# Kernel tuning notes

Hardware: AMD Instinct MI355X
Metric: run time of the kernel (lower is better)

Reference implementation:

```python
"""Hybrid decoder layer with parallel head groups (Hymba-style integration).

One sandwich-normed mixer sub-layer per layer. A single combined input projection
of the pre-normed residual feeds three head groups that run side by side:
  * native sparse attention (compressed / gathered top-k selected / sliding window
    branches, each with its own K/V, combined by sigmoid gates), partial rotary;
  * multi-scale retention in chunkwise-recurrent form (RetNet), own rotary + decay;
  * cross-attention into 256 fixed memory tokens.
Each group output is multiplied by a SiLU gate path of the group's width (Mamba-style
widening, no separate MLP), the groups are concatenated and sent through one output
projection, RMS-normed again and added to the residual.

Inputs : x (BATCH, SEQ, D_MODEL) f32, mem (BATCH, 256, D_MODEL) f32,
         positions (BATCH, SEQ) int32, per-layer weights stacked over DEPTH.
Output : (BATCH, SEQ, D_MODEL)
"""
import jax, jax.numpy as jnp
from jax import lax
import numpy as np

D_MODEL = 1024
BATCH = 16
SEQ = 2048
DEPTH = 1

MEM_LEN = 256
EPS = 1e-6

NSA_HEADS = 8
NSA_KV_GROUPS = 2
NSA_HEAD_DIM = 128
CMP_BLOCK = 32
CMP_STRIDE = 16
CMP_HIDDEN = 256
SEL_BLOCK = 64
N_SELECT = 16
WINDOW = 512
Q_BLOCK = 128
ROPE_THETA = 500000.0
ROT_DIM = NSA_HEAD_DIM // 4

RET_HEADS = 4
RET_QK_DIM = 64
RET_V_DIM = 128
RET_CHUNK = 128
RET_THETA = 10000.0

MEM_HEADS = 4
MEM_HEAD_DIM = 128

NSA_WIDTH = NSA_HEADS * NSA_HEAD_DIM
RET_WIDTH = RET_HEADS * RET_V_DIM
MEM_WIDTH = MEM_HEADS * MEM_HEAD_DIM
MIX_WIDTH = NSA_WIDTH + RET_WIDTH + MEM_WIDTH
NSA_KV_WIDTH = NSA_KV_GROUPS * NSA_HEAD_DIM
IN_SPLITS = (NSA_WIDTH, 3 * 2 * NSA_KV_WIDTH, 3 * NSA_HEADS, RET_HEADS * RET_QK_DIM,
             RET_HEADS * RET_QK_DIM, RET_WIDTH, MEM_WIDTH, MIX_WIDTH)
IN_WIDTH = 6168


def rms_norm(x, g):
    xf = x.astype(jnp.float32)
    y = xf * lax.rsqrt(jnp.mean(xf * xf, axis=-1, keepdims=True) + EPS)
    return (y * g.astype(jnp.float32)).astype(x.dtype)


def rotary(x, pos, rot_dim, theta):
    """Rotate the first rot_dim dims of x (..., T, dh) (half-split pairing); pos broadcasts to (..., T)."""
    half = rot_dim // 2
    inv_freq = theta ** (-jnp.arange(half, dtype=jnp.float32) / half)
    ang = pos.astype(jnp.float32)[..., None] * inv_freq
    cos, sin = jnp.cos(ang), jnp.sin(ang)
    x1 = x[..., :half].astype(jnp.float32)
    x2 = x[..., half:rot_dim].astype(jnp.float32)
    out = jnp.concatenate([x1 * cos - x2 * sin, x1 * sin + x2 * cos,
                           x[..., rot_dim:].astype(jnp.float32)], axis=-1)
    return out.astype(x.dtype)


def masked_softmax(s, mask):
    """Softmax over the last axis in float32; fully masked rows give zeros."""
    s = jnp.where(mask, s.astype(jnp.float32), -jnp.inf)
    m = jnp.max(s, axis=-1, keepdims=True)
    m = jnp.where(jnp.isfinite(m), m, 0.0)
    p = jnp.exp(s - m)
    return p / jnp.maximum(jnp.sum(p, axis=-1, keepdims=True), 1e-30)


def compress_blocks(k, pos_emb, w1, w2):
    """NSA compression phi: overlapping blocks (length CMP_BLOCK, stride CMP_STRIDE) +
    intra-block position embedding -> 2-layer MLP -> one key/value per block.
    k: (B, G, T, dh) -> (B, G, N_CMP, dh)"""
    B, G, T, dh = k.shape
    n_cmp = (T - CMP_BLOCK) // CMP_STRIDE + 1
    idx = np.arange(n_cmp)[:, None] * CMP_STRIDE + np.arange(CMP_BLOCK)[None, :]
    blocks = k[:, :, idx] + pos_emb.astype(k.dtype)
    h = jax.nn.gelu(blocks.reshape(B, G, n_cmp, CMP_BLOCK * dh) @ w1)
    return h @ w2


def nsa_heads(q, k_cmp, v_cmp, k_slc, v_slc, k_win, v_win, gates,
              cmp_pos_k, cmp_w1_k, cmp_w2_k, cmp_pos_v, cmp_w1_v, cmp_w2_v):
    """q: (B, G, R, T, dh); k_*/v_*: (B, G, T, dh); gates: (B, T, 3, H). Returns (B, T, H*dh)."""
    B, G, R, T, dh = q.shape
    scale = dh ** -0.5
    t = np.arange(T)

    n_cmp = (T - CMP_BLOCK) // CMP_STRIDE + 1
    cmp_start = np.arange(n_cmp) * CMP_STRIDE
    kc = compress_blocks(k_cmp, cmp_pos_k, cmp_w1_k, cmp_w2_k)
    vc = compress_blocks(v_cmp, cmp_pos_v, cmp_w1_v, cmp_w2_v)
    s = jnp.einsum('bgrtd,bgnd->bgrtn', q, kc) * scale
    p_cmp = masked_softmax(s, (cmp_start + CMP_BLOCK - 1)[None, :] <= t[:, None])
    o_cmp = jnp.einsum('bgrtn,bgnd->bgrtd', p_cmp.astype(vc.dtype), vc)

    n_sb = T // SEL_BLOCK
    sel_start = np.arange(n_sb) * SEL_BLOCK
    overlap = np.clip(np.minimum(cmp_start[:, None] + CMP_BLOCK, sel_start[None, :] + SEL_BLOCK)
                      - np.maximum(cmp_start[:, None], sel_start[None, :]), 0, None)
    overlap = jnp.asarray(overlap.astype(np.float32) / CMP_BLOCK)
    imp = jnp.einsum('bgrtn,nj->bgtj', p_cmp, overlap)
    blk = np.arange(n_sb)[None, :]
    cur = (t // SEL_BLOCK)[:, None]
    forced = (blk == 0) | (blk == cur) | (blk == cur - 1)
    valid = blk * SEL_BLOCK <= t[:, None]
    imp = jnp.where(forced, jnp.inf, jnp.where(valid, imp, -jnp.inf))
    n_sel = min(N_SELECT, n_sb)
    _, sel_idx = lax.top_k(imp, n_sel)

    kb_slc = k_slc.reshape(B, G, n_sb, SEL_BLOCK, dh)
    vb_slc = v_slc.reshape(B, G, n_sb, SEL_BLOCK, dh)
    k_win_pad = jnp.pad(k_win, ((0, 0), (0, 0), (WINDOW, 0), (0, 0)))
    v_win_pad = jnp.pad(v_win, ((0, 0), (0, 0), (WINDOW, 0), (0, 0)))
    nqb = T // Q_BLOCK
    gather = jax.vmap(lambda kg, ig: kg[ig])

    def one_block(item):
        b = item // nqb
        t0 = (item % nqb) * Q_BLOCK
        qb = lax.dynamic_slice_in_dim(q[b], t0, Q_BLOCK, axis=2)
        tq = t0 + jnp.arange(Q_BLOCK)
        idx = lax.dynamic_slice_in_dim(sel_idx[b], t0, Q_BLOCK, axis=1)
        ks = gather(kb_slc[b], idx).reshape(G, Q_BLOCK, n_sel * SEL_BLOCK, dh)
        vs = gather(vb_slc[b], idx).reshape(G, Q_BLOCK, n_sel * SEL_BLOCK, dh)
        kpos = (idx[..., None] * SEL_BLOCK + jnp.arange(SEL_BLOCK)).reshape(G, Q_BLOCK, -1)
        s_sl = jnp.einsum('grqd,gqkd->grqk', qb, ks) * scale
        p_sl = masked_softmax(s_sl, (kpos <= tq[None, :, None])[:, None])
        o_sl = jnp.einsum('grqk,gqkd->grqd', p_sl.astype(vs.dtype), vs)
        kw = lax.dynamic_slice_in_dim(k_win_pad[b], t0, Q_BLOCK + WINDOW, axis=1)
        vw = lax.dynamic_slice_in_dim(v_win_pad[b], t0, Q_BLOCK + WINDOW, axis=1)
        kwpos = t0 - WINDOW + jnp.arange(Q_BLOCK + WINDOW)
        rel = tq[:, None] - kwpos[None, :]
        mask_w = (rel >= 0) & (rel < WINDOW) & (kwpos[None, :] >= 0)
        s_w = jnp.einsum('grqd,gkd->grqk', qb, kw) * scale
        p_w = masked_softmax(s_w, mask_w)
        o_w = jnp.einsum('grqk,gkd->grqd', p_w.astype(vw.dtype), vw)
        return o_sl, o_w

    o_slc, o_win = lax.map(one_block, jnp.arange(B * nqb))

    def unblock(o):
        return o.reshape(B, nqb, G, R, Q_BLOCK, dh).transpose(0, 2, 3, 1, 4, 5).reshape(B, G, R, T, dh)

    o_slc, o_win = unblock(o_slc), unblock(o_win)
    g = gates.reshape(B, T, 3, G, R).transpose(2, 0, 3, 4, 1)[..., None]
    o = g[0] * o_cmp + g[1] * o_slc + g[2] * o_win
    return o.transpose(0, 3, 1, 2, 4).reshape(B, T, G * R * dh)


def retention_heads(q, k, v, pos, gn_gain):
    """Multi-scale retention, chunkwise recurrent. q,k: (B, H, T, dk), v: (B, H, T, dv)."""
    B, H, T, dk = q.shape
    dv = v.shape[-1]
    q = rotary(q, pos, dk, RET_THETA)
    k = rotary(k, pos, dk, RET_THETA) * (dk ** -0.5)
    log_gamma = jnp.log1p(-(2.0 ** (-5.0 - jnp.arange(H, dtype=jnp.float32))))
    C = RET_CHUNK
    n = jnp.arange(C, dtype=jnp.float32)
    diff = n[:, None] - n[None, :]
    decay = jnp.where(diff >= 0, jnp.exp(log_gamma[:, None, None] * jnp.maximum(diff, 0.0)), 0.0)
    xi = jnp.exp(log_gamma[:, None] * (n + 1.0))[..., None]
    zeta = jnp.exp(log_gamma[:, None] * (C - 1.0 - n))[..., None]
    gamma_c = jnp.exp(log_gamma * C)[:, None, None]
    nc = T // C

    def to_chunks(a):
        return a.reshape(B, H, nc, C, a.shape[-1]).transpose(2, 0, 1, 3, 4)

    def step(state, inp):
        qc, kc, vc = inp
        inner = jnp.einsum('bhnd,bhmd->bhnm', qc, kc) * decay
        out = (jnp.einsum('bhnm,bhme->bhne', inner, vc)
               + jnp.einsum('bhnd,bhde->bhne', qc, state) * xi)
        state = state * gamma_c + jnp.einsum('bhmd,bhme->bhde', kc * zeta, vc)
        return state, out

    state0 = jnp.zeros((B, H, dk, dv), jnp.float32)
    _, o = lax.scan(step, state0, (to_chunks(q), to_chunks(k), to_chunks(v)))
    o = o.transpose(1, 0, 3, 2, 4).reshape(B, T, H, dv).astype(jnp.float32)
    mu = jnp.mean(o, axis=-1, keepdims=True)
    var = jnp.mean(jnp.square(o - mu), axis=-1, keepdims=True)
    o = ((o - mu) * lax.rsqrt(var + EPS)).reshape(B, T, H * dv) * gn_gain.astype(jnp.float32)
    return o.astype(v.dtype)


def memory_heads(qm, mem_n, w_mem_kv):
    """Cross-attention into memory tokens. qm: (B, T, MEM_HEADS, dh), mem_n: (B, M, D)."""
    B, M, _ = mem_n.shape
    kv = (mem_n @ w_mem_kv).reshape(B, M, 2, MEM_HEADS, MEM_HEAD_DIM)
    km, vm = kv[:, :, 0], kv[:, :, 1]
    s = jnp.einsum('bthd,bmhd->bhtm', qm, km) * (MEM_HEAD_DIM ** -0.5)
    p = jax.nn.softmax(s.astype(jnp.float32), axis=-1)
    o = jnp.einsum('bhtm,bmhd->bthd', p.astype(vm.dtype), vm)
    return o.reshape(B, qm.shape[1], MEM_WIDTH)


def hybrid_layer(x, mem, positions, norm_pre, w_in, cmp_pos_k, cmp_w1_k, cmp_w2_k,
                 cmp_pos_v, cmp_w1_v, cmp_w2_v, ret_gn, mem_norm, w_mem_kv, w_out, norm_post):
    B, T, _ = x.shape
    h = rms_norm(x, norm_pre)
    z = h @ w_in
    q_nsa, kv_nsa, g_nsa, q_ret, k_ret, v_ret, q_mem, gate = jnp.split(
        z, list(np.cumsum(IN_SPLITS)[:-1]), axis=-1)

    R = NSA_HEADS // NSA_KV_GROUPS
    q_nsa = q_nsa.reshape(B, T, NSA_KV_GROUPS, R, NSA_HEAD_DIM).transpose(0, 2, 3, 1, 4)
    q_nsa = rotary(q_nsa, positions[:, None, None, :], ROT_DIM, ROPE_THETA)
    kvn = kv_nsa.reshape(B, T, 3, 2, NSA_KV_GROUPS, NSA_HEAD_DIM).transpose(2, 3, 0, 4, 1, 5)
    kpos = positions[:, None, :]
    k_cmp = rotary(kvn[0, 0], kpos, ROT_DIM, ROPE_THETA)
    k_slc = rotary(kvn[1, 0], kpos, ROT_DIM, ROPE_THETA)
    k_win = rotary(kvn[2, 0], kpos, ROT_DIM, ROPE_THETA)
    gates = jax.nn.sigmoid(g_nsa).reshape(B, T, 3, NSA_HEADS)
    o_nsa = nsa_heads(q_nsa, k_cmp, kvn[0, 1], k_slc, kvn[1, 1], k_win, kvn[2, 1], gates,
                      cmp_pos_k, cmp_w1_k, cmp_w2_k, cmp_pos_v, cmp_w1_v, cmp_w2_v)

    q_ret = q_ret.reshape(B, T, RET_HEADS, RET_QK_DIM).transpose(0, 2, 1, 3)
    k_ret = k_ret.reshape(B, T, RET_HEADS, RET_QK_DIM).transpose(0, 2, 1, 3)
    v_ret = v_ret.reshape(B, T, RET_HEADS, RET_V_DIM).transpose(0, 2, 1, 3)
    o_ret = retention_heads(q_ret, k_ret, v_ret, positions[:, None, :], ret_gn)

    o_mem = memory_heads(q_mem.reshape(B, T, MEM_HEADS, MEM_HEAD_DIM), rms_norm(mem, mem_norm), w_mem_kv)

    mixed = jnp.concatenate([o_nsa, o_ret, o_mem], axis=-1) * jax.nn.silu(gate)
    y = mixed @ w_out
    return x + rms_norm(y, norm_post)


def setup_inputs(seed: int = 0) -> dict:
    key = jax.random.key(seed)
    ks = jax.random.split(key, 20)
    f32 = jnp.float32

    def w(k, shape, fan_in):
        return jax.random.normal(k, shape, f32) * (fan_in ** -0.5)

    def gain(k, shape):
        return 1.0 + 0.05 * jax.random.normal(k, shape, f32)

    x = jax.random.normal(ks[0], (BATCH, SEQ, D_MODEL), f32)
    mem = jax.random.normal(ks[1], (BATCH, MEM_LEN, D_MODEL), f32)
    offsets = jax.random.randint(ks[2], (BATCH, 1), 0, 1024, dtype=jnp.int32)
    positions = (offsets + jnp.arange(SEQ, dtype=jnp.int32)[None, :]).astype(jnp.int32)
    L = DEPTH
    return {
        "x": x,
        "mem": mem,
        "positions": positions,
        "norm_pre": gain(ks[3], (L, D_MODEL)),
        "w_in": w(ks[4], (L, D_MODEL, IN_WIDTH), D_MODEL),
        "cmp_pos_k": 0.1 * jax.random.normal(ks[5], (L, CMP_BLOCK, NSA_HEAD_DIM), f32),
        "cmp_w1_k": w(ks[6], (L, CMP_BLOCK * NSA_HEAD_DIM, CMP_HIDDEN), CMP_BLOCK * NSA_HEAD_DIM),
        "cmp_w2_k": w(ks[7], (L, CMP_HIDDEN, NSA_HEAD_DIM), CMP_HIDDEN),
        "cmp_pos_v": 0.1 * jax.random.normal(ks[8], (L, CMP_BLOCK, NSA_HEAD_DIM), f32),
        "cmp_w1_v": w(ks[9], (L, CMP_BLOCK * NSA_HEAD_DIM, CMP_HIDDEN), CMP_BLOCK * NSA_HEAD_DIM),
        "cmp_w2_v": w(ks[10], (L, CMP_HIDDEN, NSA_HEAD_DIM), CMP_HIDDEN),
        "ret_gn": gain(ks[11], (L, RET_WIDTH)),
        "mem_norm": gain(ks[12], (L, D_MODEL)),
        "w_mem_kv": w(ks[13], (L, D_MODEL, 2 * MEM_WIDTH), D_MODEL),
        "w_out": w(ks[14], (L, MIX_WIDTH, D_MODEL), MIX_WIDTH),
        "norm_post": gain(ks[15], (L, D_MODEL)),
    }


def reference(x, mem, positions, norm_pre, w_in, cmp_pos_k, cmp_w1_k, cmp_w2_k,
              cmp_pos_v, cmp_w1_v, cmp_w2_v, ret_gn, mem_norm, w_mem_kv, w_out, norm_post):
    for layer in range(DEPTH):
        x = hybrid_layer(x, mem, positions, norm_pre[layer], w_in[layer],
                         cmp_pos_k[layer], cmp_w1_k[layer], cmp_w2_k[layer],
                         cmp_pos_v[layer], cmp_w1_v[layer], cmp_w2_v[layer],
                         ret_gn[layer], mem_norm[layer], w_mem_kv[layer],
                         w_out[layer], norm_post[layer])
    return x
```

## Files before the change

### kernel.hip

```cpp
#include <hip/hip_runtime.h>
#include <hip/hip_cooperative_groups.h>
#include <cstdio>
#include <cstdint>
namespace cg = cooperative_groups;

#ifndef MEGA
#define MEGA 1
#endif
#ifndef PROBE_DUP
#define PROBE_DUP -1
#endif
#ifndef PROBE_ATT
#define PROBE_ATT 1
#endif

typedef _Float16 f16;
typedef _Float16 f16x8 __attribute__((ext_vector_type(8)));
typedef _Float16 f16x4 __attribute__((ext_vector_type(4)));
typedef float f32x16 __attribute__((ext_vector_type(16)));
typedef float f32x4 __attribute__((ext_vector_type(4)));
#define DI __device__ __forceinline__
#define MFMA(a, b, c) __builtin_amdgcn_mfma_f32_32x32x16_f16((a), (b), (c), 0, 0, 0)
#define SBAR() __builtin_amdgcn_sched_barrier(0)
#define LAS __attribute__((address_space(3)))

constexpr int NB = 16, NT = 2048, DM = 1024, NTOK = NB * NT, ZW = 6144;
constexpr int ZC_QN = 0, ZC_KV = 1024, ZC_QR = 2560, ZC_KR = 2816, ZC_VR = 3072, ZC_QM = 3584, ZC_GATE = 4096;
constexpr float QSCALE = 0.08838834764831845f * 1.4426950408889634f;
constexpr float THR = 8.f;
constexpr float NEG = -1e30f;

constexpr size_t al256(size_t x) { return (x + 255) / 256 * 256; }
constexpr size_t WS_Z = 0;
constexpr size_t WS_GATES = WS_Z + (size_t)NTOK * ZW * 2;
constexpr size_t WS_WINT = WS_GATES + (size_t)NTOK * 24 * 4;
constexpr size_t WS_WOUTT = WS_WINT + al256((size_t)6168 * 1024 * 2);
constexpr size_t WS_WMEMT = WS_WOUTT + (size_t)1024 * 2048 * 2;
constexpr size_t WS_W1T = WS_WMEMT + (size_t)1024 * 1024 * 2;
constexpr size_t WS_W2T = WS_W1T + (size_t)2 * 256 * 4096 * 2;
constexpr size_t WS_MEMN = WS_W2T + (size_t)2 * 128 * 256 * 2;
constexpr size_t WS_KVM = WS_MEMN + (size_t)4096 * 1024 * 2;
constexpr size_t WS_ROT = WS_KVM + (size_t)4096 * 1024 * 2;
constexpr size_t WS_PB1 = WS_ROT + (size_t)NTOK * 48 * 2 * 4;
constexpr size_t WS_HID = WS_PB1 + (size_t)2 * 16 * 256 * 4;
constexpr size_t WS_KC = WS_HID + (size_t)2 * 4096 * 256 * 2;
constexpr size_t WS_PSS = WS_KC + (size_t)2 * 4096 * 128 * 2;
constexpr size_t WS_CTR = WS_PSS + (size_t)NTOK * 16 * 4;
constexpr size_t WS_BAR = WS_CTR + 4096;
constexpr size_t WS_Y = WS_BAR + 16384;
constexpr size_t WS_END = WS_Y + (size_t)NTOK * 1024 * 2;

constexpr int LDS_IMG = 8 * 128 * 144;
constexpr int LDS_BYTES = LDS_IMG + 64;

struct Params {
  const float* x; const float* mem; const int* pos; const float* norm_pre; const float* w_in;
  const float* cpk; const float* w1k; const float* w2k; const float* cpv; const float* w1v; const float* w2v;
  const float* ret_gn; const float* mem_norm; const float* w_mem_kv; const float* w_out; const float* norm_post;
  float* out; char* ws;
  int dry;
  int pad_;
};

DI int crow(int r, int h) { return (r & 3) + 8 * (r >> 2) + 4 * h; }
DI unsigned swz128(int r, int c) { return (unsigned)(r * 128 + ((c ^ ((r >> 1) & 7)) << 4)); }
DI unsigned off_a(int row, int ch) { return (unsigned)(2048 * (row >> 3) + 512 * (ch >> 2) + 64 * (row & 7) + 16 * ((ch & 3) ^ ((row >> 2) & 3))); }
DI float xhalf_max(float v) { auto rr = __builtin_amdgcn_permlane32_swap(__float_as_uint(v), __float_as_uint(v), false, false); return fmaxf(__uint_as_float(rr[0]), __uint_as_float(rr[1])); }
DI float xhalf_sum(float v) { auto rr = __builtin_amdgcn_permlane32_swap(__float_as_uint(v), __float_as_uint(v), false, false); return __uint_as_float(rr[0]) + __uint_as_float(rr[1]); }
DI float fexp2(float x) { return __builtin_amdgcn_exp2f(x); }
DI float sigmoidf_(float x) { return __builtin_amdgcn_rcpf(1.f + __expf(-x)); }
DI float siluf_(float x) { return x * __builtin_amdgcn_rcpf(1.f + __expf(-x)); }
DI float gelu_tanh(float x) { float u = 0.7978845608028654f * (x + 0.044715f * x * x * x); float e = __expf(2.f * u); float t = 1.f - 2.f / (e + 1.f); return 0.5f * x * (1.f + t); }
template <int OFF> DI f16x4 tr_read(unsigned addr) { f16x4 r; asm volatile("ds_read_b64_tr_b16 %0, %1 offset:%2" : "=&v"(r) : "v"(addr), "i"(OFF) : "memory"); return r; }

struct TrU { const float* src; f16* dst; int N, ldd, k0, n0, remap; };
DI void tr_decode(const Params& p, int u, TrU& t) {
  char* ws = p.ws;
  int kt, nt; t.remap = 0;
  if (u < 1552) { t.src = p.w_in; t.N = 6168; t.dst = (f16*)(ws + WS_WINT); t.ldd = 1024; kt = u / 97; nt = u - kt * 97; t.remap = 1; }
  else if (u < 2064) { u -= 1552; t.src = p.w_out; t.N = 1024; t.dst = (f16*)(ws + WS_WOUTT); t.ldd = 2048; kt = u >> 4; nt = u & 15; }
  else if (u < 2320) { u -= 2064; t.src = p.w_mem_kv; t.N = 1024; t.dst = (f16*)(ws + WS_WMEMT); t.ldd = 1024; kt = u >> 4; nt = u & 15; }
  else if (u < 2832) { u -= 2320; const int kv = u >> 8, v = u & 255; t.src = kv ? p.w1v : p.w1k; t.N = 256; t.dst = (f16*)(ws + WS_W1T) + (size_t)kv * 256 * 4096; t.ldd = 4096; kt = v >> 2; nt = v & 3; }
  else { u -= 2832; const int kv = u >> 3, v = u & 7; t.src = kv ? p.w2v : p.w2k; t.N = 128; t.dst = (f16*)(ws + WS_W2T) + (size_t)kv * 128 * 256; t.ldd = 256; kt = v >> 1; nt = v & 1; }
  t.k0 = kt * 64; t.n0 = nt * 64;
}
DI void tr_load(const TrU& t, float (&v)[8], int tid) {
#pragma unroll
  for (int i = 0; i < 8; ++i) { const int e = tid + 512 * i, kk = e >> 6, nn = e & 63; const int n = min(t.n0 + nn, t.N - 1); v[i] = t.src[(size_t)(t.k0 + kk) * t.N + n]; }
}
constexpr int N_TR_UNITS = 2848;

#define MFMA16(a, b, c) __builtin_amdgcn_mfma_f32_16x16x32_f16((a), (b), (c), 0, 0, 0)
DI void phase_prep(const Params& p, char* smem) {
  const int tid = threadIdx.x, lane = tid & 63, wid = tid >> 6;
  const int G = gridDim.x;
  char* ws = p.ws;
  if (blockIdx.x == 0 && tid < 128) ((unsigned*)(ws + WS_CTR))[tid] = 0u;
  {
    LAS unsigned char* lds_ = (LAS unsigned char*)smem;
    {
      float wv[48];
#pragma unroll
      for (int i = 0; i < 48; ++i) { const int e = tid + 512 * i, k = e / 24, n = e - 24 * k; wv[i] = p.w_in[(size_t)k * 6168 + 2560 + n]; }
#pragma unroll
      for (int i = 0; i < 48; ++i) { const int e = tid + 512 * i, k = e / 24, n = e - 24 * k; *(LAS f16*)(lds_ + 32768 + n * 2064 + k * 2) = (f16)wv[i]; }
    }
    for (int e = tid; e < 8 * 1032; e += 512) { const int n = 24 + e / 1032, k = e % 1032; *(LAS f16*)(lds_ + 32768 + n * 2064 + k * 2) = (f16)0.f; }
    __syncthreads();
  }
  {
    float* tile = (float*)smem;
    int u = blockIdx.x; TrU t; float v[8];
    if (u < N_TR_UNITS) { tr_decode(p, u, t); tr_load(t, v, tid); }
    while (u < N_TR_UNITS) {
#pragma unroll
      for (int i = 0; i < 8; ++i) { const int e = tid + 512 * i; tile[(e >> 6) * 65 + (e & 63)] = v[i]; }
      __syncthreads();
      TrU tn = t; const int un = u + G;
      if (un < N_TR_UNITS) { tr_decode(p, un, tn); tr_load(tn, v, tid); }
#pragma unroll
      for (int i = 0; i < 4; ++i) {
        const int e = tid + 512 * i, nn = e >> 5, kk = (e & 31) * 2; const int n = t.n0 + nn;
        if (n < t.N) {
          int nd = n;
          if (t.remap) nd = (n < 2560) ? n : ((n < 2584) ? (6144 + n - 2560) : (n - 24));
          typedef _Float16 h2 __attribute__((ext_vector_type(2)));
          h2 w; w[0] = (f16)tile[kk * 65 + nn]; w[1] = (f16)tile[(kk + 1) * 65 + nn];
          *(h2*)(t.dst + (size_t)nd * t.ldd + t.k0 + kk) = w;
        }
      }
      __syncthreads();
      t = tn; u = un;
    }
  }
  f16* H = (f16*)p.out; f16* MEMN = (f16*)(ws + WS_MEMN);
#define RMS_ROW(V, DST) do { float ss_ = 0.f; \
      _Pragma("unroll") for (int i = 0; i < 4; ++i) ss_ += V[i][0] * V[i][0] + V[i][1] * V[i][1] + V[i][2] * V[i][2] + V[i][3] * V[i][3]; \
      _Pragma("unroll") for (int o = 32; o >= 1; o >>= 1) ss_ += __shfl_xor(ss_, o); \
      const float rstd_ = rsqrtf(ss_ * (1.f / 1024.f) + 1e-6f); \
      _Pragma("unroll") for (int i = 0; i < 4; ++i) { f16x4 o4; o4[0] = (f16)(V[i][0] * rstd_ * gn[i][0]); o4[1] = (f16)(V[i][1] * rstd_ * gn[i][1]); o4[2] = (f16)(V[i][2] * rstd_ * gn[i][2]); o4[3] = (f16)(V[i][3] * rstd_ * gn[i][3]); \
        *(f16x4*)((DST) + i * 256 + lane * 4) = o4; } } while (0)
#define RMS_LOAD(V, SRC) do { _Pragma("unroll") for (int i = 0; i < 4; ++i) V[i] = *(const f32x4*)((SRC) + i * 256 + lane * 4); } while (0)
  {
    f32x4 gn[4];
#pragma unroll
    for (int i = 0; i < 4; ++i) gn[i] = *(const f32x4*)(p.norm_pre + i * 256 + lane * 4);
    f32x4 va[4], vb[4], na[4], nb[4];
    float* GATES = (float*)(ws + WS_GATES);
    LAS unsigned char* lds_ = (LAS unsigned char*)smem;
    const int fr = lane & 15, fq = lane >> 4;
    for (int gi = blockIdx.x; gi < NTOK / 128; gi += G) {
      const int rowbase = 128 * gi + 16 * wid;
      { const float* s0 = p.x + (size_t)rowbase * 1024; RMS_LOAD(va, s0); RMS_LOAD(vb, s0 + 1024); }
#define RMS_STEP(CA, CB, NA, NB, j_) do { \
        if ((j_) + 1 < 8) { const float* s0 = p.x + (size_t)(rowbase + 2 * ((j_) + 1)) * 1024; RMS_LOAD(NA, s0); RMS_LOAD(NB, s0 + 1024); } \
        f16* d0 = H + (size_t)(rowbase + 2 * (j_)) * 1024; \
        RMS_ROW(CA, d0); RMS_ROW(CB, d0 + 1024); } while (0)
#pragma unroll 1
      for (int j = 0; j < 8; j += 2) { RMS_STEP(va, vb, na, nb, j); RMS_STEP(na, nb, va, vb, j + 1); }
#undef RMS_STEP
      asm volatile("s_waitcnt vmcnt(0)" ::: "memory");
      const f16* hrow = H + (size_t)(rowbase + fr) * 1024 + 8 * fq;
      f32x4 g0 = {0.f, 0.f, 0.f, 0.f}, g1 = {0.f, 0.f, 0.f, 0.f};
#pragma unroll 1
      for (int k0 = 0; k0 < 32; k0 += 16) {
        f16x8 af[16];
#pragma unroll
        for (int k = 0; k < 16; ++k) af[k] = *(const f16x8*)(hrow + 32 * (k0 + k));
#pragma unroll
        for (int k = 0; k < 16; ++k) {
          const f16x8 b0 = *(const LAS f16x8*)(lds_ + 32768 + fr * 2064 + (32 * (k0 + k) + 8 * fq) * 2);
          const f16x8 b1 = *(const LAS f16x8*)(lds_ + 32768 + (16 + fr) * 2064 + (32 * (k0 + k) + 8 * fq) * 2);
          g0 = MFMA16(b0, af[k], g0); g1 = MFMA16(b1, af[k], g1);
        }
      }
      float* gp = GATES + (size_t)(rowbase + fr) * 24 + 4 * fq;
#pragma unroll
      for (int j = 0; j < 4; ++j) { g0[j] = sigmoidf_(g0[j]); g1[j] = sigmoidf_(g1[j]); }
      *(f32x4*)gp = g0;
      if (fq < 2) *(f32x4*)(gp + 16) = g1;
    }
  }
  {
    f32x4 gn[4];
#pragma unroll
    for (int i = 0; i < 4; ++i) gn[i] = *(const f32x4*)(p.mem_norm + i * 256 + lane * 4);
    for (int u = blockIdx.x; u < 4096 / 8; u += G) {
      f32x4 va[4]; const int row = u * 8 + wid;
      RMS_LOAD(va, p.mem + (size_t)row * 1024);
      RMS_ROW(va, MEMN + (size_t)row * 1024);
    }
  }
#undef RMS_ROW
#undef RMS_LOAD
  float* ROT = (float*)(ws + WS_ROT);
  for (int e = blockIdx.x * 512 + tid; e < NTOK * 48; e += G * 512) {
    int tok = e / 48, f = e - tok * 48;
    float invf;
    if (f < 16) invf = exp2f(-((float)f / 16.f) * 18.931568569324174f);
    else invf = exp2f(-((float)(f - 16) / 32.f) * 13.287712379549449f);
    const float ang = (float)p.pos[tok] * invf;
    float sn, cs; sincosf(ang, &sn, &cs);
    ROT[(size_t)e * 2] = cs; ROT[(size_t)e * 2 + 1] = sn;
  }
  float* PB1 = (float*)(ws + WS_PB1);
  for (int u = G - 1 - (int)blockIdx.x; u < 32; u += G) {
    const int kv = u >> 4, ch = u & 15; const float* w1 = kv ? p.w1v : p.w1k; const float* cp = kv ? p.cpv : p.cpk;
    const int i0 = ch * 256 + wid * 32;
    f32x4 acc = {0.f, 0.f, 0.f, 0.f};
#pragma unroll 16
    for (int i = 0; i < 32; ++i) { const float c = cp[i0 + i]; const f32x4 w = *(const f32x4*)(w1 + (size_t)(i0 + i) * 256 + lane * 4); acc[0] += c * w[0]; acc[1] += c * w[1]; acc[2] += c * w[2]; acc[3] += c * w[3]; }
    float* red = (float*)smem;
    *(f32x4*)(red + wid * 256 + lane * 4) = acc;
    __syncthreads();
    if (tid < 256) { float sacc = 0.f;
#pragma unroll
      for (int w = 0; w < 8; ++w) sacc += red[w * 256 + tid];
      PB1[(kv * 16 + ch) * 256 + tid] = sacc; }
    __syncthreads();
  }
}

template <class KA, class KB>
DI void gemm_core(f32x16 (&acc)[4][2], const char* baseA, long strideA, unsigned voffA, const char* baseB, long strideB, unsigned voffB,
                  KA koffA, KB koffB, int nk, char* smem) {
  int tid_ = threadIdx.x; asm volatile("" : "+v"(tid_)); const int tid = tid_, lane = tid & 63, wid = tid >> 6, wm = wid >> 2, wn = wid & 3;
  const int lr = tid >> 3, lc = tid & 7;
  const unsigned so = swz128(lr, lc);
  f16x8 ra[4], rb[4], sa[4], sb[4];
#define GLOAD(RA, RB, kt) do { const char* a_ = baseA + koffA(kt) * 2; const char* b_ = baseB + koffB(kt) * 2; \
    RA[0] = *(const f16x8*)(a_ + (size_t)voffA); RA[1] = *(const f16x8*)(a_ + strideA + (size_t)voffA); RA[2] = *(const f16x8*)(a_ + 2 * strideA + (size_t)voffA); RA[3] = *(const f16x8*)(a_ + 3 * strideA + (size_t)voffA); \
    RB[0] = *(const f16x8*)(b_ + (size_t)voffB); RB[1] = *(const f16x8*)(b_ + strideB + (size_t)voffB); RB[2] = *(const f16x8*)(b_ + 2 * strideB + (size_t)voffB); RB[3] = *(const f16x8*)(b_ + 3 * strideB + (size_t)voffB); } while (0)
#define LSTORE(RA, RB, st) do { char* b_ = smem + (st) * 65536 + so; \
    *(f16x8*)(b_) = RA[0]; *(f16x8*)(b_ + 8192) = RA[1]; *(f16x8*)(b_ + 16384) = RA[2]; *(f16x8*)(b_ + 24576) = RA[3]; \
    *(f16x8*)(b_ + 32768) = RB[0]; *(f16x8*)(b_ + 32768 + 8192) = RB[1]; *(f16x8*)(b_ + 32768 + 16384) = RB[2]; *(f16x8*)(b_ + 32768 + 24576) = RB[3]; } while (0)
  const int l31 = lane & 31, h = lane >> 5, xx = (l31 >> 1) & 7;
  const unsigned fbase = l31 * 128;
  unsigned cx[4];
#pragma unroll
  for (int s = 0; s < 4; ++s) cx[s] = (unsigned)(((2 * s + h) ^ xx) << 4);
#define COMPUTE(kt) do { \
      const char* A = smem + ((kt) & 1) * 65536 + (128 * wm) * 128 + fbase; \
      const char* Bm = smem + ((kt) & 1) * 65536 + 32768 + (64 * wn) * 128 + fbase; \
      _Pragma("unroll") for (int s = 0; s < 4; ++s) { \
        f16x8 hf[4], wf[2]; \
        _Pragma("unroll") for (int i = 0; i < 4; ++i) hf[i] = *(const f16x8*)(A + i * 4096 + cx[s]); \
        _Pragma("unroll") for (int j = 0; j < 2; ++j) wf[j] = *(const f16x8*)(Bm + j * 4096 + cx[s]); \
        _Pragma("unroll") for (int i = 0; i < 4; ++i) _Pragma("unroll") for (int j = 0; j < 2; ++j) acc[i][j] = MFMA(wf[j], hf[i], acc[i][j]); \
      } } while (0)
  GLOAD(ra, rb, 0); GLOAD(sa, sb, 1);
  LSTORE(ra, rb, 0); __syncthreads();
  for (int kt = 0; kt < nk; kt += 2) {
    if (kt + 2 < nk) GLOAD(ra, rb, kt + 2);
    COMPUTE(kt);
    LSTORE(sa, sb, 1);
    __syncthreads();
    if (kt + 3 < nk) GLOAD(sa, sb, kt + 3);
    COMPUTE(kt + 1);
    if (kt + 2 < nk) LSTORE(ra, rb, 0);
    __syncthreads();
  }
#undef GLOAD
#undef LSTORE
#undef COMPUTE
}

template <class XF>
DI void store_tile_f16(const f32x16 (&acc)[4][2], f16* dst, long ld, char* smem, bool active, XF xf) {
  int tid_ = threadIdx.x; asm volatile("" : "+v"(tid_)); const int tid = tid_, lane = tid & 63, wid = tid >> 6, wm = wid >> 2, wn = wid & 3, l31 = lane & 31, h = lane >> 5;
  char* img = smem + wid * (128 * 144);
#pragma unroll
  for (int i = 0; i < 4; ++i)
#pragma unroll
    for (int j = 0; j < 2; ++j)
#pragma unroll
      for (int g = 0; g < 4; ++g) {
        f16x4 v; v[0] = (f16)acc[i][j][4 * g]; v[1] = (f16)acc[i][j][4 * g + 1]; v[2] = (f16)acc[i][j][4 * g + 2]; v[3] = (f16)acc[i][j][4 * g + 3];
        *(f16x4*)(img + (32 * i + l31) * 144 + (32 * j + 8 * g + 4 * h) * 2) = v;
      }
  __syncthreads();
  if (active) {
    f16* d = dst + (long)(128 * wm) * ld + 64 * wn;
#pragma unroll 2
    for (int it = 0; it < 16; ++it) {
      const int row = it * 8 + (lane >> 3), ch = lane & 7;
      const char* rowp = img + row * 144;
      f16x8 v = *(const f16x8*)(rowp + ch * 16);
      v = xf(v, rowp, 128 * wm + row, wn, ch);
      *(f16x8*)(d + (long)row * ld + ch * 8) = v;
    }
  }
  __syncthreads();
}
struct XfNone { DI f16x8 operator()(f16x8 v, const char*, int, int, int) const { return v; } };
struct XfGelu { DI f16x8 operator()(f16x8 v, const char*, int, int, int) const { f16x8 r;
#pragma unroll
  for (int e = 0; e < 8; ++e) r[e] = (f16)gelu_tanh((float)v[e]);
  return r; } };
struct XfZ {
  int seg; const float* rot;
  DI f16x8 operator()(f16x8 v, const char* rowp, int trow, int wn, int ch) const {
    f16x8 r = v;
    if (seg == 6) {
#pragma unroll
      for (int e = 0; e < 8; ++e) r[e] = (f16)siluf_((float)v[e]);
    } else if (seg == 0 || seg == 1) {
      float sc = (seg == 0) ? QSCALE : 1.f;
      if (((wn & 1) == 0) && ch < 4) {
        const f16x8 pv = *(const f16x8*)(rowp + (ch ^ 2) * 16);
        const float* rp = rot + (size_t)trow * 96 + 16 * (ch & 1);
        const bool first = ch < 2;
#pragma unroll
        for (int e2 = 0; e2 < 4; ++e2) {
          const f32x4 cs = *(const f32x4*)(rp + 4 * e2);
#pragma unroll
          for (int q = 0; q < 2; ++q) {
            const int e = 2 * e2 + q; const float c = cs[2 * q], sn = cs[2 * q + 1];
            const float x1 = first ? (float)v[e] : (float)pv[e], x2 = first ? (float)pv[e] : (float)v[e];
            r[e] = (f16)((first ? (x1 * c - x2 * sn) : (x1 * sn + x2 * c)) * sc);
          }
        }
      } else {
#pragma unroll
        for (int e = 0; e < 8; ++e) r[e] = (f16)((float)v[e] * sc);
      }
    } else if (seg == 3 || seg == 4) {
      const float sc = (seg == 4) ? 0.125f : 1.f;
      const f16x8 pv = *(const f16x8*)(rowp + (ch ^ 4) * 16);
      const float* rp = rot + (size_t)trow * 96 + 32 + 16 * (ch & 3);
      const bool first = ch < 4;
#pragma unroll
      for (int e2 = 0; e2 < 4; ++e2) {
        const f32x4 cs = *(const f32x4*)(rp + 4 * e2);
#pragma unroll
        for (int q = 0; q < 2; ++q) {
          const int e = 2 * e2 + q; const float c = cs[2 * q], sn = cs[2 * q + 1];
          const float x1 = first ? (float)v[e] : (float)pv[e], x2 = first ? (float)pv[e] : (float)v[e];
          r[e] = (f16)((first ? (x1 * c - x2 * sn) : (x1 * sn + x2 * c)) * sc);
        }
      }
    } else if (seg == 5) {
#pragma unroll
      for (int e = 0; e < 8; ++e) r[e] = (f16)((float)v[e] * QSCALE);
    }
    return r;
  }
};

struct KStd { DI long operator()(int kt) const { return (long)kt * 64; } };
struct KCmp { DI long operator()(int kt) const { return (long)(kt >> 1) * ZW + (kt & 1) * 64; } };

DI void zero_acc(f32x16 (&acc)[4][2]) {
#pragma unroll
  for (int i = 0; i < 4; ++i)
#pragma unroll
    for (int j = 0; j < 2; ++j)
#pragma unroll
      for (int r = 0; r < 16; ++r) acc[i][j][r] = 0.f;
}


constexpr int HTB = 128 * 64 * 2;
DI int lds_byte(int r, int c) { const int st = (r >> 4) * 2 + (c >> 5), rr = r & 15, cc = c & 31, ob = rr * 64 + cc * 2; return st * 1024 + (ob ^ (((ob >> 9) & 1) << 5)); }
DI void stage_rc(int b, int& R, int& C) { const int st = b / 1024, sb = b % 1024, swz = sb ^ (((sb >> 9) & 1) << 5); R = (st >> 1) * 16 + swz / 64; C = (st & 1) * 32 + (swz % 64) / 2; }
DI int perm32(int rho) { const int n = rho >> 4, i = rho & 15; return 8 * (i >> 2) + 4 * n + (i & 3); }
DI int brow_of(int bmode, int h, int R) {
  return bmode == 0 ? 128 * h + R : (bmode == 1 ? 128 * h + (R & ~31) + perm32(R & 31) : 64 * (R >> 5) + 32 * h + perm32(R & 31));
}
struct GUnit { const char* A; const char* B; int bmode, seg, pm, pn; };

template <class Sched, class Epi>
DI void gemm_stream(LAS unsigned char* lds, int K, long lda, long ldb, const Sched& S, const Epi& E) {
  int tid_ = threadIdx.x; asm volatile("" : "+v"(tid_));
  const int tid = tid_ & 511, wid = __builtin_amdgcn_readfirstlane(tid >> 6), lane = tid & 63, wr = wid >> 2, wc = wid & 3, fr = lane & 15, fq = lane >> 4;
  const int nt = K / 64;
  unsigned voffA[2], voffB0[2], voffB1[2];
#pragma unroll
  for (int i = 0; i < 2; ++i) { int R_, C_; stage_rc(tid * 16 + i * 8192, R_, C_); voffA[i] = (unsigned)(R_ * lda + C_ * 2); }
  const size_t kstep = 128, hstepA = (size_t)128 * lda;
  const unsigned ldsw = (unsigned)wid * 1024u;
  const int aoff = lds_byte(wr * 64 + fr, fq * 8), boff = lds_byte(wc * 32 + fr, fq * 8);
#define GS_SA(b, h) (((b) * 2 + (h)) * HTB)
#define GS_SB(b, h) ((4 + (b) * 2 + (h)) * HTB)
#define GS_STAGE(bufoff, gbase, voff) do { _Pragma("unroll") for (int _i = 0; _i < 2; ++_i) \
    __builtin_amdgcn_global_load_lds((const unsigned*)((const char*)(gbase) + (voff)[_i]), (LAS unsigned*)(lds + (bufoff) + ldsw + _i * 8192), 16, 0, 0); } while (0)
#define GS_LDA(dst, b, h) do { _Pragma("unroll") for (int m = 0; m < 4; ++m) _Pragma("unroll") for (int k = 0; k < 2; ++k) dst[m][k] = *(const LAS f16x8*)(lds + GS_SA(b, h) + aoff + m * 2048 + k * 1024); } while (0)
#define GS_LDB(dst, b, h) do { _Pragma("unroll") for (int n = 0; n < 2; ++n) _Pragma("unroll") for (int k = 0; k < 2; ++k) dst[n][k] = *(const LAS f16x8*)(lds + GS_SB(b, h) + boff + n * 2048 + k * 1024); } while (0)
#define GS_MMA(ai, bj, At, Bt) do { __builtin_amdgcn_s_setprio(1); _Pragma("unroll") for (int m = 0; m < 4; ++m) _Pragma("unroll") for (int n = 0; n < 2; ++n) _Pragma("unroll") for (int k = 0; k < 2; ++k) \
    acc[ai][bj][m][n] = MFMA16(Bt[n][k], At[m][k], acc[ai][bj][m][n]); __builtin_amdgcn_s_setprio(0); } while (0)
#define GS_WAIT_V(n) asm volatile("s_waitcnt vmcnt(" #n ")" ::: "memory")
#define GS_WAIT_L(n) asm volatile("s_waitcnt lgkmcnt(" #n ")" ::: "memory")
#define GS_BAR __builtin_amdgcn_s_barrier()
#define GS_SCHED __builtin_amdgcn_sched_barrier(0)
#define GS_SETB(mode) do { int tq_ = threadIdx.x; asm volatile("" : "+v"(tq_)); _Pragma("unroll") for (int _i = 0; _i < 2; ++_i) { int R_, C_; stage_rc(tq_ * 16 + _i * 8192, R_, C_); \
    voffB0[_i] = (unsigned)(brow_of(mode, 0, R_) * ldb + C_ * 2); voffB1[_i] = (unsigned)(brow_of(mode, 1, R_) * ldb + C_ * 2); } } while (0)
  GUnit cur, nxt; int ui = 0;
  if (!S.next(0, cur)) return;
  f32x4 acc[2][2][4][2];
#pragma unroll
  for (int a = 0; a < 2; ++a)
#pragma unroll
    for (int b = 0; b < 2; ++b)
#pragma unroll
      for (int m = 0; m < 4; ++m)
#pragma unroll
        for (int n = 0; n < 2; ++n) acc[a][b][m][n] = (f32x4){0.f, 0.f, 0.f, 0.f};
  f16x8 At[4][2], B0[2][2], B1[2][2];
  const char* cA = cur.A; const char* cB = cur.B;
  GS_SETB(cur.bmode);
  GS_STAGE(GS_SB(0, 0), cB, voffB0); GS_STAGE(GS_SA(0, 0), cA, voffA); GS_STAGE(GS_SB(0, 1), cB, voffB1); GS_STAGE(GS_SA(0, 1), cA + hstepA, voffA);
  if (wr == 1) GS_BAR;
  GS_WAIT_V(4); GS_BAR;
  GS_STAGE(GS_SB(1, 0), cB + kstep, voffB0); GS_STAGE(GS_SA(1, 0), cA + kstep, voffA); GS_STAGE(GS_SB(1, 1), cB + kstep, voffB1);
  GS_WAIT_V(6); GS_BAR;
  for (;;) {
    const bool has_next = S.next(ui + 1, nxt);
    const char* nA = has_next ? nxt.A : cA; const char* nB = has_next ? nxt.B : cB;
    for (int t = 0; t < nt; t += 2) {
      const bool last = (t == nt - 2);
      const char* a1 = cA + (size_t)(t + 1) * kstep;
      const char* a2 = last ? nA : cA + (size_t)(t + 2) * kstep; const char* b2 = last ? nB : cB + (size_t)(t + 2) * kstep;
      const char* a3 = a2 + kstep; const char* b3 = b2 + kstep;
      if (last && has_next) GS_SETB(nxt.bmode);
      GS_LDB(B0, 0, 0); GS_SCHED; GS_LDA(At, 0, 0); GS_STAGE(GS_SA(1, 1), a1 + hstepA, voffA);
      GS_WAIT_L(8); GS_BAR; GS_WAIT_L(0); GS_MMA(0, 0, At, B0); GS_BAR; GS_SCHED;
      GS_LDB(B1, 0, 1); GS_STAGE(GS_SB(0, 0), b2, voffB0);
      GS_BAR; GS_WAIT_L(0); GS_MMA(0, 1, At, B1); GS_BAR;
      GS_LDA(At, 0, 1); GS_STAGE(GS_SA(0, 0), a2, voffA);
      GS_BAR; GS_WAIT_L(0); GS_MMA(1, 0, At, B0); GS_BAR; GS_SCHED;
      GS_STAGE(GS_SB(0, 1), b2, voffB1);
      GS_WAIT_V(6); GS_BAR; GS_MMA(1, 1, At, B1); GS_BAR;
      GS_LDB(B0, 1, 0); GS_SCHED; GS_LDA(At, 1, 0); GS_STAGE(GS_SA(0, 1), a2 + hstepA, voffA);
      GS_WAIT_L(8); GS_BAR; GS_WAIT_L(0); GS_MMA(0, 0, At, B0); GS_BAR; GS_SCHED;
      GS_LDB(B1, 1, 1); GS_STAGE(GS_SB(1, 0), b3, voffB0);
      GS_BAR; GS_WAIT_L(0); GS_MMA(0, 1, At, B1); GS_BAR;
      GS_LDA(At, 1, 1); GS_STAGE(GS_SA(1, 0), a3, voffA);
      GS_BAR; GS_WAIT_L(0); GS_MMA(1, 0, At, B0); GS_BAR; GS_SCHED;
      GS_STAGE(GS_SB(1, 1), b3, voffB1);
      GS_WAIT_V(6); GS_BAR; GS_MMA(1, 1, At, B1); GS_BAR;
    }
    E(acc, cur, wr, wc, fr, fq);
    if (!has_next) break;
#pragma unroll
    for (int a = 0; a < 2; ++a)
#pragma unroll
      for (int b = 0; b < 2; ++b)
#pragma unroll
        for (int m = 0; m < 4; ++m)
#pragma unroll
          for (int n = 0; n < 2; ++n) acc[a][b][m][n] = (f32x4){0.f, 0.f, 0.f, 0.f};
    cur = nxt; cA = nA; cB = nB; ++ui;
  }
  GS_WAIT_V(0);
  if (wr == 0) GS_BAR;
  GS_BAR;
#undef GS_SA
#undef GS_SB
#undef GS_STAGE
#undef GS_LDA
#undef GS_LDB
#undef GS_MMA
#undef GS_WAIT_V
#undef GS_WAIT_L
#undef GS_BAR
#undef GS_SCHED
#undef GS_SETB
}

struct Sched1 {
  const char* H; const char* W; const char* MEMN; const char* WMEM; int b, G;
  DI bool next(int i, GUnit& u) const {
    int kind, mt, nt;
    if (G == 256) {
      if (i < 12) { const int xcd = b & 7, l = b >> 3; const int st = i * 8 + xcd; const int mg = st / 3, ng = st % 3; kind = 0; mt = mg * 4 + (l & 3); nt = ng * 8 + (l >> 2); }
      else return false;
    } else {
      const int L = i * G + b;
      if (L < 3072) { kind = 0; mt = L / 24; nt = L % 24; }
      else return false;
    }
    u.pm = mt; u.pn = nt;
    if (kind == 1) { u.A = MEMN + (size_t)mt * 256 * 2048; u.B = WMEM + (size_t)nt * 256 * 2048; u.seg = 8; u.bmode = 1; return true; }
    int seg = 2;
    if (nt == 4 || nt == 6 || nt == 8) seg = 1;     else if (nt == 10) seg = 3; else if (nt == 11) seg = 4;
    else if (nt == 14 || nt == 15) seg = 5; else if (nt >= 16 && nt < 24) seg = 6; else if (nt == 24) seg = 7;
    u.seg = seg; u.bmode = (seg <= 1) ? 0 : ((seg == 3 || seg == 4) ? 2 : 1);
    u.A = H + (size_t)mt * 256 * 2048; u.B = W + (size_t)(nt < 24 ? nt * 256 : 6144) * 2048;
    return true;
  }
};
DI unsigned pk2(float a, float b) { typedef _Float16 h2 __attribute__((ext_vector_type(2))); h2 v; v[0] = (f16)a; v[1] = (f16)b; return __builtin_bit_cast(unsigned, v); }
struct Epi1 {
  f16* Z; f16* KVM; float* GATES; const float* ROT;
  DI void operator()(const f32x4 (&acc)[2][2][4][2], const GUnit& u, int wr, int wc, int fr, int fq) const {
    typedef unsigned u32x4_ __attribute__((ext_vector_type(4)));
    typedef unsigned u32x2_ __attribute__((ext_vector_type(2)));
    const int seg = u.seg;
    const int row0 = u.pm * 256 + wr * 64 + fr;
    if (seg == 7) {
      if (wc == 0 && fq < 3) {
#pragma unroll
        for (int ai = 0; ai < 2; ++ai)
#pragma unroll
          for (int m = 0; m < 4; ++m) {
            float* gp = GATES + (size_t)(row0 + ai * 128 + m * 16) * 24 + 8 * fq;
            f32x4 v0 = acc[ai][0][m][0], v1 = acc[ai][0][m][1];
#pragma unroll
            for (int j = 0; j < 4; ++j) { v0[j] = sigmoidf_(v0[j]); v1[j] = sigmoidf_(v1[j]); }
            *(f32x4*)gp = v0; *(f32x4*)(gp + 4) = v1;
          }
      }
      return;
    }
    if (seg == 0 || seg == 1) {
      const float sc = (seg == 0) ? QSCALE : 1.f;
      if (wc == 0) {
#pragma unroll
        for (int ai = 0; ai < 2; ++ai) {
          f32x4 ca[4], cb[4];
#pragma unroll
          for (int m = 0; m < 4; ++m) { const float* rp = ROT + (size_t)(row0 + ai * 128 + m * 16) * 96 + 8 * fq; ca[m] = *(const f32x4*)rp; cb[m] = *(const f32x4*)(rp + 4); }
#pragma unroll
          for (int m = 0; m < 4; ++m) {
            f16* zp = Z + (size_t)(row0 + ai * 128 + m * 16) * ZW + u.pn * 256 + 4 * fq;
            const float cs[4] = {ca[m][0], ca[m][2], cb[m][0], cb[m][2]}, sn[4] = {ca[m][1], ca[m][3], cb[m][1], cb[m][3]};
#pragma unroll
            for (int bj = 0; bj < 2; ++bj) {
              const f32x4 x1 = acc[ai][bj][m][0], x2 = acc[ai][bj][m][1];
              f32x4 o1, o2;
#pragma unroll
              for (int j = 0; j < 4; ++j) { o1[j] = (x1[j] * cs[j] - x2[j] * sn[j]) * sc; o2[j] = (x1[j] * sn[j] + x2[j] * cs[j]) * sc; }
              u32x2_ w1, w2; w1.x = pk2(o1[0], o1[1]); w1.y = pk2(o1[2], o1[3]); w2.x = pk2(o2[0], o2[1]); w2.y = pk2(o2[2], o2[3]);
              __builtin_nontemporal_store(w1, (u32x2_*)(zp + bj * 128)); __builtin_nontemporal_store(w2, (u32x2_*)(zp + bj * 128 + 16));
            }
          }
        }
      } else {
#pragma unroll
        for (int ai = 0; ai < 2; ++ai)
#pragma unroll
          for (int m = 0; m < 4; ++m) {
            f16* zp = Z + (size_t)(row0 + ai * 128 + m * 16) * ZW + u.pn * 256 + 32 * wc + 4 * fq;
#pragma unroll
            for (int bj = 0; bj < 2; ++bj) {
              const f32x4 x1 = acc[ai][bj][m][0] * sc, x2 = acc[ai][bj][m][1] * sc;
              u32x2_ w1, w2; w1.x = pk2(x1[0], x1[1]); w1.y = pk2(x1[2], x1[3]); w2.x = pk2(x2[0], x2[1]); w2.y = pk2(x2[2], x2[3]);
              __builtin_nontemporal_store(w1, (u32x2_*)(zp + bj * 128)); __builtin_nontemporal_store(w2, (u32x2_*)(zp + bj * 128 + 16));
            }
          }
      }
      return;
    }
    if (seg == 3 || seg == 4) {
      const float sc = (seg == 4) ? 0.125f : 1.f;
#pragma unroll
      for (int ai = 0; ai < 2; ++ai) {
        f32x4 tt[4][4];
#pragma unroll
        for (int m = 0; m < 4; ++m) {
          const float* rp = ROT + (size_t)(row0 + ai * 128 + m * 16) * 96 + 32 + 16 * fq;
          tt[m][0] = *(const f32x4*)rp; tt[m][1] = *(const f32x4*)(rp + 4); tt[m][2] = *(const f32x4*)(rp + 8); tt[m][3] = *(const f32x4*)(rp + 12);
        }
#pragma unroll
        for (int m = 0; m < 4; ++m) {
          f16* zp = Z + (size_t)(row0 + ai * 128 + m * 16) * ZW + u.pn * 256 + 64 * wc + 8 * fq;
          const f32x4 t0 = tt[m][0], t1 = tt[m][1], t2 = tt[m][2], t3 = tt[m][3];
          const float cs[8] = {t0[0], t0[2], t1[0], t1[2], t2[0], t2[2], t3[0], t3[2]}, sn[8] = {t0[1], t0[3], t1[1], t1[3], t2[1], t2[3], t3[1], t3[3]};
          float lo[8], hi[8];
#pragma unroll
          for (int n = 0; n < 2; ++n)
#pragma unroll
            for (int j = 0; j < 4; ++j) { const int e = 4 * n + j; const float x1 = acc[ai][0][m][n][j], x2 = acc[ai][1][m][n][j]; lo[e] = (x1 * cs[e] - x2 * sn[e]) * sc; hi[e] = (x1 * sn[e] + x2 * cs[e]) * sc; }
          u32x4_ wl, wh; wl.x = pk2(lo[0], lo[1]); wl.y = pk2(lo[2], lo[3]); wl.z = pk2(lo[4], lo[5]); wl.w = pk2(lo[6], lo[7]);
          wh.x = pk2(hi[0], hi[1]); wh.y = pk2(hi[2], hi[3]); wh.z = pk2(hi[4], hi[5]); wh.w = pk2(hi[6], hi[7]);
          __builtin_nontemporal_store(wl, (u32x4_*)zp); __builtin_nontemporal_store(wh, (u32x4_*)(zp + 32));
        }
      }
      return;
    }
    f16* base = (seg == 8) ? KVM : Z; const long ld = (seg == 8) ? 1024 : ZW;
#pragma unroll
    for (int ai = 0; ai < 2; ++ai)
#pragma unroll
      for (int m = 0; m < 4; ++m) {
        f16* zp = base + (size_t)(row0 + ai * 128 + m * 16) * ld + u.pn * 256 + 32 * wc + 8 * fq;
#pragma unroll
        for (int bj = 0; bj < 2; ++bj) {
          f32x4 v0 = acc[ai][bj][m][0], v1 = acc[ai][bj][m][1];
          if (seg == 5) { v0 *= QSCALE; v1 *= QSCALE; }
          u32x4_ w; w.x = pk2(v0[0], v0[1]); w.y = pk2(v0[2], v0[3]); w.z = pk2(v1[0], v1[1]); w.w = pk2(v1[2], v1[3]);
          __builtin_nontemporal_store(w, (u32x4_*)(zp + bj * 128));
        }
      }
  }
};
DI void phase_gemm1(const Params& p, char* smem) {
  Sched1 S; S.H = (const char*)p.out; S.W = p.ws + WS_WINT; S.MEMN = p.ws + WS_MEMN; S.WMEM = p.ws + WS_WMEMT; S.b = blockIdx.x; S.G = gridDim.x;
  Epi1 E; E.Z = (f16*)(p.ws + WS_Z); E.KVM = (f16*)(p.ws + WS_KVM); E.GATES = (float*)(p.ws + WS_GATES); E.ROT = (const float*)(p.ws + WS_ROT);
  gemm_stream((LAS unsigned char*)smem, 1024, 2048, 2048, S, E);
}

struct SchedOne {
  const char* A; const char* B; int pm, pn;
  DI bool next(int i, GUnit& u) const { if (i != 0) return false; u.A = A; u.B = B; u.pm = pm; u.pn = pn; u.seg = 8; u.bmode = 1; return true; }
};
DI void memkv_unit(const Params& p, int mt, int nt, char* smem) {
  SchedOne S; S.A = p.ws + WS_MEMN + (size_t)mt * 256 * 2048; S.B = p.ws + WS_WMEMT + (size_t)nt * 256 * 2048; S.pm = mt; S.pn = nt;
  Epi1 E; E.Z = (f16*)(p.ws + WS_Z); E.KVM = (f16*)(p.ws + WS_KVM); E.GATES = (float*)(p.ws + WS_GATES); E.ROT = (const float*)(p.ws + WS_ROT);
  gemm_stream((LAS unsigned char*)smem, 1024, 2048, 2048, S, E);
}

struct Sched2 {
  const char* A; const char* W; int b, G;
  DI bool next(int i, GUnit& u) const {
    int mt, nt;
    if (G == 256) { if (i >= 2) return false; const int xcd = b & 7, l = b >> 3; const int st = i * 8 + xcd; mt = st * 8 + (l & 7); nt = l >> 3; }
    else { const int L = i * G + b; if (L >= 512) return false; mt = L >> 2; nt = L & 3; }
    u.pm = mt; u.pn = nt; u.seg = 0; u.bmode = 1;
    u.A = A + (size_t)mt * 256 * ZW * 2; u.B = W + (size_t)nt * 256 * 4096;
    return true;
  }
};
struct Epi2 {
  f16* Y; float* PSS;
  DI void operator()(const f32x4 (&acc)[2][2][4][2], const GUnit& u, int wr, int wc, int fr, int fq) const {
    typedef unsigned u32x4_ __attribute__((ext_vector_type(4)));
    const int row0 = u.pm * 256 + wr * 64 + fr, col0 = u.pn * 256 + wc * 32 + 8 * fq;
#pragma unroll
    for (int ai = 0; ai < 2; ++ai)
#pragma unroll
      for (int m = 0; m < 4; ++m) {
        const int r = row0 + ai * 128 + m * 16;
        f16* yp = Y + (size_t)r * 1024 + col0; float ss = 0.f;
#pragma unroll
        for (int bj = 0; bj < 2; ++bj) {
          const f32x4 v0 = acc[ai][bj][m][0], v1 = acc[ai][bj][m][1];
          ss += (v0[0] * v0[0] + v0[1] * v0[1]) + (v0[2] * v0[2] + v0[3] * v0[3]) + (v1[0] * v1[0] + v1[1] * v1[1]) + (v1[2] * v1[2] + v1[3] * v1[3]);
          u32x4_ w; w.x = pk2(v0[0], v0[1]); w.y = pk2(v0[2], v0[3]); w.z = pk2(v1[0], v1[1]); w.w = pk2(v1[2], v1[3]);
          *(u32x4_*)(yp + bj * 128) = w;
        }
        ss += __shfl_xor(ss, 16); ss += __shfl_xor(ss, 32);
        if (fq == 0) PSS[(size_t)r * 16 + u.pn * 4 + wc] = ss;
      }
  }
};
DI void phase_gemm2(const Params& p, char* smem) {
  Sched2 S; S.A = p.ws + WS_Z + (size_t)ZC_GATE * 2; S.W = p.ws + WS_WOUTT; S.b = blockIdx.x; S.G = gridDim.x;
  Epi2 E; E.Y = (f16*)(p.ws + WS_Y); E.PSS = (float*)(p.ws + WS_PSS);
  gemm_stream((LAS unsigned char*)smem, 2048, (long)ZW * 2, 4096, S, E);
}

struct KCmpS { int k0; DI long operator()(int kt) const { const int k = kt + k0; return (long)(k >> 1) * ZW + (k & 1) * 64; } };
struct KStdS { int k0; DI long operator()(int kt) const { return (long)(kt + k0) * 64; } };
DI void unit_drain() { asm volatile("s_waitcnt vmcnt(0)" ::: "memory"); __syncthreads(); }
DI void publish_arrive(unsigned* ctr) {
  __builtin_amdgcn_fence(__ATOMIC_RELEASE, "agent");
  asm volatile("s_waitcnt vmcnt(0)" ::: "memory");
  __hip_atomic_fetch_add(ctr, 1u, __ATOMIC_RELAXED, __HIP_MEMORY_SCOPE_AGENT);
}
DI void wait_count(unsigned* ctr, unsigned target) {
  if (threadIdx.x == 0) {
    unsigned sp = 0;
    while (__hip_atomic_load(ctr, __ATOMIC_RELAXED, __HIP_MEMORY_SCOPE_AGENT) < target) { __builtin_amdgcn_s_sleep(2); if (++sp > (1u << 24)) break; }
    __builtin_amdgcn_fence(__ATOMIC_ACQUIRE, "agent");
    asm volatile("s_waitcnt vmcnt(0)" ::: "memory");
  }
  __syncthreads();
}
DI void csplit_unit(const Params& p, int kv, int b, int ks, char* smem) {
  int tid_ = threadIdx.x; asm volatile("" : "+v"(tid_)); const int tid = tid_, lane = tid & 63, wid = tid >> 6;
  const int lr = tid >> 3, lc = tid & 7;
  const char* Z = (const char*)(p.ws + WS_Z);
  const char* W1 = (const char*)(p.ws + WS_W1T) + (size_t)kv * 256 * 4096 * 2;
  const unsigned voffA = (unsigned)((lr & 31) * 16 * ZW * 2 + (lr >> 5) * 256 + lc * 16);
  const unsigned voffB = (unsigned)(lr * 8192 + lc * 16);
  f32x16 acc[4][2]; zero_acc(acc);
  KCmpS ka; ka.k0 = ks * 8; KStdS kb; kb.k0 = ks * 8;
  gemm_core(acc, Z + ((size_t)(b * NT) * ZW + ZC_KV + kv * 256) * 2, (long)32 * 16 * ZW * 2, voffA, W1, 64 * 8192, voffB, ka, kb, 8, smem);
  float* slab = p.out + (size_t)(((kv * 16 + b) * 8 + ks)) * 65536;
#pragma unroll
  for (int i = 0; i < 4; ++i)
#pragma unroll
    for (int j = 0; j < 2; ++j)
#pragma unroll
      for (int g = 0; g < 4; ++g) {
        f32x4 v; v[0] = acc[i][j][4 * g]; v[1] = acc[i][j][4 * g + 1]; v[2] = acc[i][j][4 * g + 2]; v[3] = acc[i][j][4 * g + 3];
        *(f32x4*)(slab + (size_t)((((wid * 4 + i) * 2 + j) * 4 + g) * 64 + lane) * 4) = v;
      }
  unit_drain();
}
DI void cfin_unit(const Params& p, int kv, int b, char* smem) {
  int tid_ = threadIdx.x; asm volatile("" : "+v"(tid_)); const int tid = tid_, lane = tid & 63, wid = tid >> 6, wn = wid & 3, l31 = lane & 31, h = lane >> 5;
  const int lr = tid >> 3, lc = tid & 7;
  f16* HID = (f16*)(p.ws + WS_HID) + (size_t)kv * 4096 * 256;
  wait_count((unsigned*)(p.ws + WS_CTR) + 16 + kv * 16 + b, 8u);
  {
    float* bias = (float*)(smem + 131072);
    if (tid < 256) { const float* PB1 = (const float*)(p.ws + WS_PB1) + kv * 16 * 256; float sacc = 0.f; for (int c = 0; c < 16; ++c) sacc += PB1[c * 256 + tid]; bias[tid] = sacc; }
    __syncthreads();
    f32x16 acc[4][2];
#pragma unroll
    for (int j = 0; j < 2; ++j)
#pragma unroll
      for (int r = 0; r < 16; ++r) { const float bv = bias[64 * wn + 32 * j + crow(r, h)]; acc[0][j][r] = bv; acc[1][j][r] = bv; acc[2][j][r] = bv; acc[3][j][r] = bv; }
    const float* slab0 = p.out + (size_t)((kv * 16 + b) * 8) * 65536;
#pragma unroll 1
    for (int ks = 0; ks < 8; ks += 2) {
      const float* slab = slab0 + (size_t)ks * 65536;
#pragma unroll
      for (int i = 0; i < 4; ++i) {
#pragma unroll
        for (int qh = 0; qh < 2; ++qh) {
          f32x4 tv[4], tw[4];
#pragma unroll
          for (int q = 0; q < 4; ++q) {
            const size_t o_ = (size_t)(((wid * 4 + i) * 8 + 4 * qh + q) * 64 + lane) * 4;
            tv[q] = *(const f32x4*)(slab + o_); tw[q] = *(const f32x4*)(slab + 65536 + o_);
          }
#pragma unroll
          for (int g = 0; g < 4; ++g) {
            acc[i][qh][4 * g] += tv[g][0] + tw[g][0]; acc[i][qh][4 * g + 1] += tv[g][1] + tw[g][1]; acc[i][qh][4 * g + 2] += tv[g][2] + tw[g][2]; acc[i][qh][4 * g + 3] += tv[g][3] + tw[g][3];
          }
        }
      }
    }
    __syncthreads();
    {
      const int wm = wid >> 2;
      char* img = smem + wid * (128 * 144);
#pragma unroll
      for (int i = 0; i < 4; ++i)
#pragma unroll
        for (int j = 0; j < 2; ++j)
#pragma unroll
          for (int g = 0; g < 4; ++g) {
            f16x4 v; v[0] = (f16)acc[i][j][4 * g]; v[1] = (f16)acc[i][j][4 * g + 1]; v[2] = (f16)acc[i][j][4 * g + 2]; v[3] = (f16)acc[i][j][4 * g + 3];
            *(f16x4*)(img + (32 * i + l31) * 144 + (32 * j + 8 * g + 4 * h) * 2) = v;
          }
      __syncthreads();
#pragma unroll 2
      for (int it = 0; it < 16; ++it) {
        const int row = it * 8 + (lane >> 3), ch = lane & 7;
        const int slot = 128 * wm + row; const int lrr = slot & 63, ii = slot >> 6;
        const int n = (lrr & 31) + 32 * ii, g = lrr >> 5;
        f16x8 v = *(const f16x8*)(img + row * 144 + ch * 16);
        v = XfGelu()(v, nullptr, 0, 0, 0);
        *(f16x8*)(HID + (size_t)(b * 256 + g * 128 + n) * 256 + 64 * wn + ch * 8) = v;
      }
      __syncthreads();
    }
  }
  __threadfence_block();
  __syncthreads();
  {
    const char* W2 = (const char*)(p.ws + WS_W2T) + (size_t)kv * 128 * 256 * 2;
    const unsigned voff = (unsigned)(lr * 512 + lc * 16);
    f32x16 acc[4][2]; zero_acc(acc);
    gemm_core(acc, (const char*)HID + (size_t)(b * 256) * 512, 64 * 512, voff, W2, 64 * 512, voff, KStd(), KStd(), 4, smem);
    if (l31 == 31) {
#pragma unroll
      for (int j = 0; j < 2; ++j)
#pragma unroll
        for (int r = 0; r < 16; ++r) acc[3][j][r] = 0.f;
    }
    f16* KC = (f16*)(p.ws + WS_KC) + (size_t)kv * 4096 * 128;
    store_tile_f16(acc, KC + (size_t)(b * 256) * 128, 128, smem, wn < 2, XfNone());
  }
  unit_drain();
}

struct KV128 { f16x8 k[2], v[2]; };
DI void kv_gload(KV128& r, const char* K, const char* V, unsigned voff, long ldb) {
  r.k[0] = *(const f16x8*)(K + (size_t)voff); r.k[1] = *(const f16x8*)(K + 32 * ldb + (size_t)voff);
  r.v[0] = *(const f16x8*)(V + (size_t)voff); r.v[1] = *(const f16x8*)(V + 32 * ldb + (size_t)voff);
}
DI void kv_lstore(const KV128& r, char* stage, unsigned so) {
  *(f16x8*)(stage + so) = r.k[0]; *(f16x8*)(stage + so + 8192) = r.k[1];
  *(f16x8*)(stage + 16384 + so) = r.v[0]; *(f16x8*)(stage + 16384 + so + 8192) = r.v[1];
}
DI void qk128(f32x16& p0, f32x16& p1, const char* Kst, const f16x8 (&qf)[8], unsigned kbe, unsigned kbo) {
  const f32x16 zero = {0.f, 0.f, 0.f, 0.f, 0.f, 0.f, 0.f, 0.f, 0.f, 0.f, 0.f, 0.f, 0.f, 0.f, 0.f, 0.f};
  f16x8 ka[4], kb[4];
#define QK_LD(dst, s0) do { dst[0] = *(const f16x8*)(Kst + kbe + 512 * ((s0) >> 1)); dst[1] = *(const f16x8*)(Kst + kbe + 512 * ((s0) >> 1) + 8192); \
    dst[2] = *(const f16x8*)(Kst + kbo + 512 * ((s0) >> 1)); dst[3] = *(const f16x8*)(Kst + kbo + 512 * ((s0) >> 1) + 8192); } while (0)
  QK_LD(ka, 0);
  QK_LD(kb, 2);
  p0 = MFMA(ka[0], qf[0], zero); p1 = MFMA(ka[1], qf[0], zero); p0 = MFMA(ka[2], qf[1], p0); p1 = MFMA(ka[3], qf[1], p1);
  QK_LD(ka, 4);
  p0 = MFMA(kb[0], qf[2], p0); p1 = MFMA(kb[1], qf[2], p1); p0 = MFMA(kb[2], qf[3], p0); p1 = MFMA(kb[3], qf[3], p1);
  QK_LD(kb, 6);
  p0 = MFMA(ka[0], qf[4], p0); p1 = MFMA(ka[1], qf[4], p1); p0 = MFMA(ka[2], qf[5], p0); p1 = MFMA(ka[3], qf[5], p1);
  p0 = MFMA(kb[0], qf[6], p0); p1 = MFMA(kb[1], qf[6], p1); p0 = MFMA(kb[2], qf[7], p0); p1 = MFMA(kb[3], qf[7], p1);
#undef QK_LD
  __builtin_amdgcn_sched_group_barrier(0x100, 8, 0);
  __builtin_amdgcn_sched_group_barrier(0x008, 4, 0);
  __builtin_amdgcn_sched_group_barrier(0x100, 4, 0);
  __builtin_amdgcn_sched_group_barrier(0x008, 4, 0);
  __builtin_amdgcn_sched_group_barrier(0x100, 4, 0);
  __builtin_amdgcn_sched_group_barrier(0x008, 8, 0);
}
DI f16x8 pack8(const f32x16& x, int s) {
  f16x8 r;
#pragma unroll
  for (int j = 0; j < 8; ++j) r[j] = (f16)x[8 * s + j];
  return r;
}
struct VFrag { f16x4 l0, h0, l1, h1, l2, h2, l3, h3; };
template <int DT> DI void pv_rd(VFrag& f, unsigned vb0, unsigned vb1) {
  f.l0 = tr_read<512 * DT>(vb0); f.h0 = tr_read<512 * DT + 2048>(vb1);
  f.l1 = tr_read<512 * DT + 4096>(vb0); f.h1 = tr_read<512 * DT + 4096 + 2048>(vb1);
  f.l2 = tr_read<512 * DT + 8192>(vb0); f.h2 = tr_read<512 * DT + 8192 + 2048>(vb1);
  f.l3 = tr_read<512 * DT + 12288>(vb0); f.h3 = tr_read<512 * DT + 12288 + 2048>(vb1);
}
DI void pv_mm(f32x16& od, const VFrag& f, const f16x8 (&pb)[4]) {
#define PK(L, H) (f16x8){L[0], L[1], L[2], L[3], H[0], H[1], H[2], H[3]}
  od = MFMA(PK(f.l0, f.h0), pb[0], od);
  od = MFMA(PK(f.l1, f.h1), pb[1], od);
  od = MFMA(PK(f.l2, f.h2), pb[2], od);
  od = MFMA(PK(f.l3, f.h3), pb[3], od);
#undef PK
}
DI void pv_tile(f32x16 (&o)[4], unsigned vb0, unsigned vb1, const f32x16& p0, const f32x16& p1) {
  f16x8 pb[4]; pb[0] = pack8(p0, 0); pb[1] = pack8(p0, 1); pb[2] = pack8(p1, 0); pb[3] = pack8(p1, 1);
  VFrag fa, fb;
  pv_rd<0>(fa, vb0, vb1);
  pv_rd<1>(fb, vb0, vb1);
  asm volatile("s_waitcnt lgkmcnt(8)" ::: "memory"); SBAR();
  pv_mm(o[0], fa, pb);
  pv_rd<2>(fa, vb0, vb1);
  asm volatile("s_waitcnt lgkmcnt(8)" ::: "memory"); SBAR();
  pv_mm(o[1], fb, pb);
  pv_rd<3>(fb, vb0, vb1);
  asm volatile("s_waitcnt lgkmcnt(8)" ::: "memory"); SBAR();
  pv_mm(o[2], fa, pb);
  asm volatile("s_waitcnt lgkmcnt(0)" ::: "memory"); SBAR();
  pv_mm(o[3], fb, pb);
}
DI void qk_exp(f32x16& n0, f32x16& n1, const char* Kst, const f16x8 (&qf)[8], unsigned kbe, unsigned kbo, f32x16& c0, f32x16& c1, float me, float& ps) {
  const f32x16 zero = {0.f, 0.f, 0.f, 0.f, 0.f, 0.f, 0.f, 0.f, 0.f, 0.f, 0.f, 0.f, 0.f, 0.f, 0.f, 0.f};
  f16x8 ka[4], kb[4];
#define QK_LD(dst, s0) do { dst[0] = *(const f16x8*)(Kst + kbe + 512 * ((s0) >> 1)); dst[1] = *(const f16x8*)(Kst + kbe + 512 * ((s0) >> 1) + 8192); \
    dst[2] = *(const f16x8*)(Kst + kbo + 512 * ((s0) >> 1)); dst[3] = *(const f16x8*)(Kst + kbo + 512 * ((s0) >> 1) + 8192); } while (0)
#define EXP8(c, b0) do { _Pragma("unroll") for (int j_ = 0; j_ < 8; ++j_) { c[(b0) + j_] = fexp2(c[(b0) + j_] - me); s_ += c[(b0) + j_]; } } while (0)
  float s_ = 0.f;
  QK_LD(ka, 0);
  n0 = MFMA(ka[0], qf[0], zero); n1 = MFMA(ka[1], qf[0], zero); n0 = MFMA(ka[2], qf[1], n0); n1 = MFMA(ka[3], qf[1], n1);
  QK_LD(kb, 2);
  EXP8(c0, 0);
  n0 = MFMA(kb[0], qf[2], n0); n1 = MFMA(kb[1], qf[2], n1); n0 = MFMA(kb[2], qf[3], n0); n1 = MFMA(kb[3], qf[3], n1);
  QK_LD(ka, 4);
  EXP8(c0, 8);
  n0 = MFMA(ka[0], qf[4], n0); n1 = MFMA(ka[1], qf[4], n1); n0 = MFMA(ka[2], qf[5], n0); n1 = MFMA(ka[3], qf[5], n1);
  QK_LD(kb, 6);
  EXP8(c1, 0);
  n0 = MFMA(kb[0], qf[6], n0); n1 = MFMA(kb[1], qf[6], n1); n0 = MFMA(kb[2], qf[7], n0); n1 = MFMA(kb[3], qf[7], n1);
  EXP8(c1, 8);
  ps = s_;
#undef QK_LD
}
DI void exp_only(f32x16& c0, f32x16& c1, float me, float& ps) {
  float s_ = 0.f;
  EXP8(c0, 0); EXP8(c0, 8); EXP8(c1, 0); EXP8(c1, 8);
  ps = s_;
#undef EXP8
}
DI void pv_max(f32x16 (&o)[4], unsigned vb0, unsigned vb1, const f32x16& p0, const f32x16& p1, const f32x16& n0, const f32x16& n1, float& pm) {
  f16x8 pb[4]; pb[0] = pack8(p0, 0); pb[1] = pack8(p0, 1); pb[2] = pack8(p1, 0); pb[3] = pack8(p1, 1);
  VFrag fa;
  float mx = n0[0];
  pv_rd<0>(fa, vb0, vb1);
  asm volatile("s_waitcnt lgkmcnt(0)" ::: "memory"); SBAR();
  pv_mm(o[0], fa, pb);
  pv_rd<1>(fa, vb0, vb1);
#pragma unroll
  for (int r = 1; r < 8; ++r) mx = fmaxf(mx, n0[r]);
  asm volatile("s_waitcnt lgkmcnt(0)" ::: "memory"); SBAR();
  pv_mm(o[1], fa, pb);
  pv_rd<2>(fa, vb0, vb1);
#pragma unroll
  for (int r = 8; r < 16; ++r) mx = fmaxf(mx, n0[r]);
  asm volatile("s_waitcnt lgkmcnt(0)" ::: "memory"); SBAR();
  pv_mm(o[2], fa, pb);
  pv_rd<3>(fa, vb0, vb1);
#pragma unroll
  for (int r = 0; r < 8; ++r) mx = fmaxf(mx, n1[r]);
  asm volatile("s_waitcnt lgkmcnt(0)" ::: "memory"); SBAR();
  pv_mm(o[3], fa, pb);
#pragma unroll
  for (int r = 8; r < 16; ++r) mx = fmaxf(mx, n1[r]);
  pm = mx;
}
DI float rowmax32(const f32x16& c0, const f32x16& c1) {
  float pm = c0[0];
#pragma unroll
  for (int r = 1; r < 16; ++r) pm = fmaxf(pm, c0[r]);
#pragma unroll
  for (int r = 0; r < 16; ++r) pm = fmaxf(pm, c1[r]);
  return xhalf_max(pm);
}
DI void osm_decide(float pmn, float& m, float& l, f32x16 (&o)[4]) {
  if (!__all(pmn - m <= THR)) {
    float mn = fmaxf(m, pmn); float alpha = fexp2(m - mn); m = mn; l *= alpha;
#pragma unroll
    for (int d = 0; d < 4; ++d)
#pragma unroll
      for (int r = 0; r < 16; ++r) o[d][r] *= alpha;
  }
}
DI void osm_step(f32x16& p0, f32x16& p1, float& m, float& l, f32x16 (&o)[4], bool sel = true) {
  float pm = p0[0];
#pragma unroll
  for (int r = 1; r < 16; ++r) pm = fmaxf(pm, p0[r]);
#pragma unroll
  for (int r = 0; r < 16; ++r) pm = fmaxf(pm, p1[r]);
  pm = xhalf_max(pm);
  pm = sel ? pm : NEG;
  if (!__all(pm - m <= THR)) {
    float mn = fmaxf(m, pm); float alpha = fexp2(m - mn); m = mn; l *= alpha;
#pragma unroll
    for (int d = 0; d < 4; ++d)
#pragma unroll
      for (int r = 0; r < 16; ++r) o[d][r] *= alpha;
  }
  const float me = sel ? m : 1e30f;
  float ps = 0.f;
#pragma unroll
  for (int r = 0; r < 16; ++r) { p0[r] = fexp2(p0[r] - me); ps += p0[r]; }
#pragma unroll
  for (int r = 0; r < 16; ++r) { p1[r] = fexp2(p1[r] - me); ps += p1[r]; }
  l += ps;
}
DI void zero_o(f32x16 (&o)[4]) {
#pragma unroll
  for (int d = 0; d < 4; ++d)
#pragma unroll
    for (int r = 0; r < 16; ++r) o[d][r] = 0.f;
}


DI void glds16(const char* g, LAS unsigned char* l) { __builtin_amdgcn_global_load_lds((const unsigned*)g, (LAS unsigned*)l, 16, 0, 0); }
DI unsigned dma_voff128(int wid, int lane, long ldb) {
  const int r3 = wid >> 1, c2 = ((wid & 1) << 1) | (lane >> 5), r7 = (lane >> 2) & 7, x = lane & 3;
  const int row = 8 * r3 + r7, rr = ((r7 >> 2) | ((r3 & 1) << 1)) & 3, ch = 4 * c2 + (x ^ rr);
  return (unsigned)(row * ldb + ch * 16);
}
DI unsigned dma_voff64(int wid, int lane, long ldb) {
  const int row = 8 * wid + (lane >> 3), c = (lane & 7) ^ ((row >> 1) & 7);
  return (unsigned)(row * ldb + c * 16);
}
DI void dma_kv128(LAS unsigned char* stage, unsigned ldsw, const char* K, const char* V, unsigned voff, long ldb) {
  glds16(K + (size_t)voff, stage + ldsw); glds16(K + 32 * ldb + (size_t)voff, stage + ldsw + 8192);
  glds16(V + (size_t)voff, stage + 16384 + ldsw); glds16(V + 32 * ldb + (size_t)voff, stage + 16384 + ldsw + 8192);
}
#define VWAIT(n) asm volatile("s_waitcnt vmcnt(" #n ")" ::: "memory")
DI void ring_wait4(int rem) {
  if (rem >= 3) VWAIT(12); else if (rem == 2) VWAIT(8); else if (rem == 1) VWAIT(4); else VWAIT(0);
}
DI void ring_wait3(int rem) {
  if (rem >= 3) VWAIT(9); else if (rem == 2) VWAIT(6); else if (rem == 1) VWAIT(3); else VWAIT(0);
}
DI void ring_bar() { asm volatile("s_waitcnt lgkmcnt(0)" ::: "memory"); __builtin_amdgcn_s_barrier(); asm volatile("" ::: "memory"); }

DI void nsa_unit(const Params& p, int b, int g, int qt, char* smem) {
  const int wid = __builtin_amdgcn_readfirstlane(threadIdx.x >> 6);
  int tid_ = threadIdx.x; asm volatile("" : "+v"(tid_)); const int tid = tid_, lane = tid & 63, l31 = lane & 31, h = lane >> 5;
  const int tl = 8 * wid + (l31 >> 2), rr = l31 & 3, head = 4 * g + rr;
  const int t = 64 * qt + tl;
  const unsigned row = (unsigned)(b * NT + t);
  char* Zc = p.ws + WS_Z;
  LAS unsigned char* lds = (LAS unsigned char*)smem;
  const unsigned ldsw = (unsigned)wid * 1024u;
  const char* KC = p.ws + WS_KC + (size_t)((b * 2 + g) * 128) * 256;
  const char* VC = KC + (size_t)4096 * 256;
  const unsigned cvo = dma_voff128(wid, lane, 256), zvo = dma_voff128(wid, lane, ZW * 2);
  const char* Zb = Zc + (size_t)b * NT * ZW * 2;
  const int cKs = ZC_KV + 512 + g * 128, cVs = ZC_KV + 768 + g * 128, cKw = ZC_KV + 1024 + g * 128, cVw = ZC_KV + 1280 + g * 128;
  const int nwin = (qt >= 8) ? 9 : (qt + 1);
  const int NTILE = 3 + qt + nwin;
#define NSA_ISSUE(n_) do { const int n__ = (n_); LAS unsigned char* st__ = lds + (n__ & 3) * 32768; \
    if (n__ < 2) dma_kv128(st__, ldsw, KC + n__ * 64 * 256, VC + n__ * 64 * 256, cvo, 256); \
    else if (n__ < 3 + qt) { const size_t ko__ = (size_t)(64 * (qt - (n__ - 2))) * ZW * 2; dma_kv128(st__, ldsw, Zb + ko__ + cKs * 2, Zb + ko__ + cVs * 2, zvo, ZW * 2); } \
    else { const size_t ko__ = (size_t)(64 * (qt - (n__ - 3 - qt))) * ZW * 2; dma_kv128(st__, ldsw, Zb + ko__ + cKw * 2, Zb + ko__ + cVw * 2, zvo, ZW * 2); } } while (0)
  f16x8 qf[8];
  {
    const char* qrow = Zc + (size_t)((row * ZW + ZC_QN + head * 128 + 8 * h) * 2u);
#pragma unroll
    for (int s = 0; s < 8; ++s) qf[s] = *(const f16x8*)(qrow + 32 * s);
  }
  f32x4 rt[4];
  { const float* rp = (const float*)(p.ws + WS_ROT) + (size_t)row * 96 + 16 * h;
#pragma unroll
    for (int i = 0; i < 4; ++i) rt[i] = *(const f32x4*)(rp + 4 * i); }
  float g0, g1, g2;
  { const float* gp = (const float*)(p.ws + WS_GATES) + (size_t)(row * 24u + head); g0 = gp[0]; g1 = gp[8]; g2 = gp[16]; }
  NSA_ISSUE(2);
  wait_count((unsigned*)(p.ws + WS_CTR) + 64 + b, 2u);
  NSA_ISSUE(0); NSA_ISSUE(1);
  int issued = 3;
  const unsigned kbe = 2048 * (l31 >> 3) + 64 * (l31 & 7) + 16 * ((h) ^ ((l31 >> 2) & 3));
  const unsigned kbo = 2048 * (l31 >> 3) + 64 * (l31 & 7) + 16 * ((2 + h) ^ ((l31 >> 2) & 3));
  const int q4 = (lane & 15) >> 2, p4 = lane & 3, blk = (lane >> 4) & 1;
  const unsigned sbase = (unsigned)(uintptr_t)smem;
  const unsigned vr0 = sbase + 16384 + 64 * (4 * h + q4) + 16 * ((2 * blk + (p4 >> 1)) ^ (h)) + 8 * (p4 & 1);
  const unsigned vr1 = sbase + 16384 + 64 * (4 * h + q4) + 16 * ((2 * blk + (p4 >> 1)) ^ (2 + h)) + 8 * (p4 & 1);
  char* otg = (char*)p.out + (size_t)(64u << 20) + (size_t)(((b * 2 + g) * 32 + qt)) * 65536 + tid * 16;
  f32x16 o[4];
  unsigned selmask;
  {
    ring_wait4(0); ring_bar();
    {
#pragma unroll
      for (int e = 0; e < 8; ++e) {
        const float cs = rt[e >> 1][2 * (e & 1)], sn = rt[e >> 1][2 * (e & 1) + 1];
        const float x1 = (float)qf[0][e], x2 = (float)qf[1][e];
        qf[0][e] = (f16)((x1 * cs - x2 * sn) * QSCALE); qf[1][e] = (f16)((x1 * sn + x2 * cs) * QSCALE);
      }
#pragma unroll
      for (int s = 2; s < 8; ++s)
#pragma unroll
        for (int e = 0; e < 8; ++e) qf[s][e] = (f16)((float)qf[s][e] * QSCALE);
    }
    f32x16 c0, c1, c2, c3;
    qk128(c0, c1, smem, qf, kbe, kbo);
    qk128(c2, c3, smem + 32768, qf, kbe, kbo);
    const int nmax = (t - 31) >> 4;
    float mx = NEG;
#pragma unroll
    for (int r = 0; r < 16; ++r) {
      const int n = crow(r, h);
      c0[r] = (n <= nmax) ? c0[r] : NEG; c1[r] = (n + 32 <= nmax) ? c1[r] : NEG; c2[r] = (n + 64 <= nmax) ? c2[r] : NEG; c3[r] = (n + 96 <= nmax) ? c3[r] : NEG;
      mx = fmaxf(mx, fmaxf(fmaxf(c0[r], c1[r]), fmaxf(c2[r], c3[r])));
    }
    mx = xhalf_max(mx);
    float ls = 0.f;
#pragma unroll
    for (int r = 0; r < 16; ++r) {
      c0[r] = (c0[r] > -1e29f) ? fexp2(c0[r] - mx) : 0.f; c1[r] = (c1[r] > -1e29f) ? fexp2(c1[r] - mx) : 0.f;
      c2[r] = (c2[r] > -1e29f) ? fexp2(c2[r] - mx) : 0.f; c3[r] = (c3[r] > -1e29f) ? fexp2(c3[r] - mx) : 0.f;
      ls += (c0[r] + c1[r]) + (c2[r] + c3[r]);
    }
    ls = xhalf_sum(ls);
    const float inv = (ls > 0.f) ? 1.f / ls : 0.f;
#pragma unroll
    for (int r = 0; r < 16; ++r) { c0[r] *= inv; c1[r] *= inv; c2[r] *= inv; c3[r] *= inv; }
    if (qt <= 15) {
      selmask = (1u << (qt + 1)) - 1u;
    } else {
      float av[16], cv[16];
#pragma unroll
      for (int k = 0; k < 4; ++k)
#pragma unroll
        for (int gg = 0; gg < 4; ++gg) {
          const f32x16& c = (k == 0) ? c0 : (k == 1) ? c1 : (k == 2) ? c2 : c3;
          float half3 = 0.5f * c[4 * gg + 3];
          av[4 * k + gg] = c[4 * gg] + c[4 * gg + 1] + c[4 * gg + 2] + half3; cv[4 * k + gg] = half3;
        }
      float imp[16];
#pragma unroll
      for (int i = 0; i < 16; ++i) {
        auto x2 = __builtin_amdgcn_permlane32_swap(__float_as_uint(cv[i]), __float_as_uint(cv[i]), false, false);
        float oc = h ? __uint_as_float(x2[0]) : __uint_as_float(x2[1]);
        cv[i] = oc;
      }
#pragma unroll
      for (int i = 0; i < 16; ++i) {
        float carry = h ? cv[i] : (i > 0 ? cv[i - 1] : 0.f);
        float v = av[i] + carry;
        v += __shfl_xor(v, 1); v += __shfl_xor(v, 2);
        imp[i] = v;
      }
      float* impL = (float*)(smem + 131072) + wid * 256;
      if (rr == 0) {
#pragma unroll
        for (int i = 0; i < 16; ++i) impL[(l31 >> 2) * 32 + 2 * i + h] = imp[i];
      }
      asm volatile("s_waitcnt lgkmcnt(0)" ::: "memory");
      __builtin_amdgcn_wave_barrier();
      const int sub = rr + 4 * h;
      const float* vrow = impL + (l31 >> 2) * 32;
      f32x4 mine = *(const f32x4*)(vrow + 4 * sub);
      int cnt[4] = {0, 0, 0, 0};
#pragma unroll 4
      for (int j2 = 1; j2 <= qt - 2; ++j2) {
        float w = vrow[j2];
#pragma unroll
        for (int e = 0; e < 4; ++e) { int j = 4 * sub + e; cnt[e] += (w > mine[e] || (w == mine[e] && j2 < j)) ? 1 : 0; }
      }
      unsigned nib = 0;
#pragma unroll
      for (int e = 0; e < 4; ++e) { int j = 4 * sub + e; if (j >= 1 && j <= qt - 2 && cnt[e] < 13) nib |= 1u << j; }
      nib |= (unsigned)__shfl_xor((int)nib, 1); nib |= (unsigned)__shfl_xor((int)nib, 2); nib |= (unsigned)__shfl_xor((int)nib, 32);
      selmask = nib | 1u | (1u << qt) | (1u << (qt - 1));
    }
    zero_o(o);
    pv_tile(o, vr0, vr1, c0, c1);
    pv_tile(o, vr0 + 32768, vr1 + 32768, c2, c3);
#pragma unroll
    for (int d = 0; d < 4; ++d)
#pragma unroll
      for (int g2_ = 0; g2_ < 2; ++g2_) {
        f16x8 v;
#pragma unroll
        for (int e = 0; e < 8; ++e) v[e] = (f16)(g0 * o[d][8 * g2_ + e]);
        *(f16x8*)(otg + (2 * d + g2_) * 8192) = v;
      }
  }
  f16x8 rv[8];
#define NSA_STEP(n_) do { ring_wait4(issued - 1 - (n_)); ring_bar(); while (issued <= (n_) + 2 && issued < NTILE) { NSA_ISSUE(issued); ++issued; } } while (0)
  float m, l = 0.f;
  zero_o(o);
  {
    const int na = 2, nb = 2 + qt;
    f32x16 c0, c1;
    NSA_STEP(na);
    qk128(c0, c1, smem + (na & 3) * 32768, qf, kbe, kbo);
    {
      int tlx = tl - 4 * h; asm volatile("" : "+v"(tlx));
#pragma unroll
      for (int r = 0; r < 16; ++r) { const int key = crow(r, 0); c0[r] = (key <= tlx) ? c0[r] : NEG; c1[r] = (key + 32 <= tlx) ? c1[r] : NEG; }
    }
    m = rowmax32(c0, c1);
    bool selc = true;
    f32x16 x0, x1;
#define SLC_STEP(C0, C1, X0, X1) do { \
      NSA_STEP(n + 1); \
      const float me = selc ? m : 1e30f; float ps, pmn; \
      qk_exp(X0, X1, smem + ((n + 1) & 3) * 32768, qf, kbe, kbo, C0, C1, me, ps); \
      l += ps; \
      pv_max(o, vr0 + (n & 3) * 32768, vr1 + (n & 3) * 32768, C0, C1, X0, X1, pmn); \
      const bool seln = (selmask >> (qt - (n + 1 - 2))) & 1u; \
      pmn = xhalf_max(pmn); pmn = seln ? pmn : NEG; \
      osm_decide(pmn, m, l, o); \
      selc = seln; } while (0)
    int n = na;
    for (; n + 1 < nb; n += 2) { SLC_STEP(c0, c1, x0, x1); ++n; SLC_STEP(x0, x1, c0, c1); --n; }
    if (n < nb) { SLC_STEP(c0, c1, x0, x1); c0 = x0; c1 = x1; }
#undef SLC_STEP
#pragma unroll
    for (int k = 0; k < 8; ++k) rv[k] = *(const f16x8*)(otg + k * 8192);
    { const float me = selc ? m : 1e30f; float ps; exp_only(c0, c1, me, ps); l += ps; pv_tile(o, vr0 + (nb & 3) * 32768, vr1 + (nb & 3) * 32768, c0, c1); }
  }
  {
    float lt = xhalf_sum(l); float sc = g1 / lt;
#pragma unroll
    for (int d = 0; d < 4; ++d)
#pragma unroll
      for (int g2_ = 0; g2_ < 2; ++g2_) {
        f16x8 v = rv[2 * d + g2_];
#pragma unroll
        for (int e = 0; e < 8; ++e) v[e] = (f16)((float)v[e] + sc * o[d][8 * g2_ + e]);
        *(f16x8*)(otg + (2 * d + g2_) * 8192) = v;
      }
  }
  f16* mp = (f16*)(Zc + (size_t)((row * ZW + ZC_GATE + head * 128 + 4 * h) * 2u));
  f16x8 pvs[8]; f16x4 gts[16];
  l = 0.f; zero_o(o);
  {
    const int na = 3 + qt, nb = NTILE - 1;
    f32x16 c0, c1;
    NSA_STEP(na);
    qk128(c0, c1, smem + (na & 3) * 32768, qf, kbe, kbo);
    {
      int tlx = tl - 4 * h; asm volatile("" : "+v"(tlx));
#pragma unroll
      for (int r = 0; r < 16; ++r) { const int key = crow(r, 0); c0[r] = (key <= tlx) ? c0[r] : NEG; c1[r] = (key + 32 <= tlx) ? c1[r] : NEG; }
    }
    m = rowmax32(c0, c1);
    f32x16 x0, x1;
#define WIN_STEP(C0, C1, X0, X1) do { \
      NSA_STEP(n + 1); \
      float ps, pmn; \
      qk_exp(X0, X1, smem + ((n + 1) & 3) * 32768, qf, kbe, kbo, C0, C1, m, ps); \
      l += ps; \
      pv_max(o, vr0 + (n & 3) * 32768, vr1 + (n & 3) * 32768, C0, C1, X0, X1, pmn); \
      pmn = xhalf_max(pmn); \
      osm_decide(pmn, m, l, o); } while (0)
    int n = na;
    for (; n + 1 < nb; n += 2) { WIN_STEP(c0, c1, x0, x1); ++n; WIN_STEP(x0, x1, c0, c1); --n; }
    if (n < nb) { WIN_STEP(c0, c1, x0, x1); c0 = x0; c1 = x1; }
#undef WIN_STEP
    if (nwin == 9) {
      int tlx = tl - 4 * h; asm volatile("" : "+v"(tlx));
#pragma unroll
      for (int r = 0; r < 16; ++r) { const int key = crow(r, 0); c0[r] = (key > tlx) ? c0[r] : NEG; c1[r] = (key + 32 > tlx) ? c1[r] : NEG; }
    }
#pragma unroll
    for (int i = 0; i < 8; ++i) pvs[i] = *(const f16x8*)(otg + i * 8192);
#pragma unroll
    for (int i = 0; i < 16; ++i) gts[i] = *(const f16x4*)(mp + 32 * (i >> 2) + 8 * (i & 3));
    { float ps; exp_only(c0, c1, m, ps); l += ps; pv_tile(o, vr0 + (nb & 3) * 32768, vr1 + (nb & 3) * 32768, c0, c1); }
  }
#undef NSA_STEP
#undef NSA_ISSUE
  const float scw = g2 / xhalf_sum(l);
#pragma unroll
  for (int d = 0; d < 4; ++d)
#pragma unroll
    for (int g2_ = 0; g2_ < 2; ++g2_) {
      const f16x8 pv = pvs[2 * d + g2_];
#pragma unroll
      for (int q = 0; q < 2; ++q) {
        const int gg = 2 * g2_ + q;
        const f16x4 gt = gts[4 * d + gg]; f16x4 v;
#pragma unroll
        for (int e = 0; e < 4; ++e) v[e] = (f16)(((float)pv[4 * q + e] + scw * o[d][4 * gg + e]) * siluf_((float)gt[e]));
        *(f16x4*)(mp + 32 * d + 8 * gg) = v;
      }
    }
  ring_bar();
}

DI void mem_unit(const Params& p, int b, int hm, int half, char* smem) {
  const int wid = __builtin_amdgcn_readfirstlane(threadIdx.x >> 6);
  int tid_ = threadIdx.x; asm volatile("" : "+v"(tid_)); const int tid = tid_, lane = tid & 63, l31 = lane & 31, h = lane >> 5;
  f16* Z = (f16*)(p.ws + WS_Z);
  LAS unsigned char* lds = (LAS unsigned char*)smem;
  const unsigned ldsw = (unsigned)wid * 1024u;
  const char* Kb = p.ws + WS_KVM + ((size_t)(b * 256) * 1024 + hm * 128) * 2;
  const char* Vb = Kb + 1024;
  const unsigned kvo = dma_voff128(wid, lane, 2048);
  const size_t row0 = (size_t)b * NT + 1024 * half + 32 * wid + l31;
  wait_count((unsigned*)(p.ws + WS_CTR) + 80 + b, 4u);
  f16x8 qa[8], qb[8];
#define MEM_QLOAD(Q, i_) do { const f16* qrow = Z + (row0 + 256 * (i_)) * ZW + ZC_QM + hm * 128 + 8 * h; \
    _Pragma("unroll") for (int s = 0; s < 8; ++s) Q[s] = *(const f16x8*)(qrow + 16 * s); } while (0)
  MEM_QLOAD(qa, 0);
#pragma unroll
  for (int i = 0; i < 4; ++i) dma_kv128(lds + i * 32768, ldsw, Kb + (size_t)(64 * i) * 2048, Vb + (size_t)(64 * i) * 2048, kvo, 2048);
  const unsigned kbe = 2048 * (l31 >> 3) + 64 * (l31 & 7) + 16 * ((h) ^ ((l31 >> 2) & 3));
  const unsigned kbo = 2048 * (l31 >> 3) + 64 * (l31 & 7) + 16 * ((2 + h) ^ ((l31 >> 2) & 3));
  const int q4 = (lane & 15) >> 2, p4 = lane & 3, blk = (lane >> 4) & 1;
  const unsigned sbase = (unsigned)(uintptr_t)smem;
  const unsigned vr0 = sbase + 16384 + 64 * (4 * h + q4) + 16 * ((2 * blk + (p4 >> 1)) ^ (h)) + 8 * (p4 & 1);
  const unsigned vr1 = sbase + 16384 + 64 * (4 * h + q4) + 16 * ((2 * blk + (p4 >> 1)) ^ (2 + h)) + 8 * (p4 & 1);
  asm volatile("s_waitcnt vmcnt(0)" ::: "memory");
  ring_bar();
#define MEM_QTILE(Q, QN, i_) do { \
    f16* mp = Z + (row0 + 256 * (i_)) * ZW + ZC_GATE + 1536 + hm * 128 + 4 * h; \
    f16x4 gts[16]; \
    _Pragma("unroll") for (int i = 0; i < 16; ++i) gts[i] = *(const f16x4*)(mp + 32 * (i >> 2) + 8 * (i & 3)); \
    if ((i_) + 1 < 4) MEM_QLOAD(QN, (i_) + 1); \
    f32x16 o[4]; zero_o(o); \
    float m = NEG, l = 0.f; \
    _Pragma("unroll 1") for (int kt = 0; kt < 4; ++kt) { \
      f32x16 p0, p1; \
      qk128(p0, p1, smem + kt * 32768, Q, kbe, kbo); \
      osm_step(p0, p1, m, l, o); \
      pv_tile(o, vr0 + kt * 32768, vr1 + kt * 32768, p0, p1); \
    } \
    const float inv = 1.f / xhalf_sum(l); \
    _Pragma("unroll") for (int d = 0; d < 4; ++d) \
      _Pragma("unroll") for (int gg = 0; gg < 4; ++gg) { \
        const f16x4 gt = gts[4 * d + gg]; f16x4 v; \
        _Pragma("unroll") for (int e = 0; e < 4; ++e) v[e] = (f16)(o[d][4 * gg + e] * inv * siluf_((float)gt[e])); \
        *(f16x4*)(mp + 32 * d + 8 * gg) = v; \
      } } while (0)
#pragma unroll 1
  for (int i2 = 0; i2 < 4; i2 += 2) { MEM_QTILE(qa, qb, i2); MEM_QTILE(qb, qa, i2 + 1); }
#undef MEM_QTILE
#undef MEM_QLOAD
  ring_bar();
}

DI void ret_qk(f32x16& n0, f32x16& n1, const char* stg, const f16x8 (&qf)[4], int l31, int h, int xx) {
  const f32x16 zero = {0.f, 0.f, 0.f, 0.f, 0.f, 0.f, 0.f, 0.f, 0.f, 0.f, 0.f, 0.f, 0.f, 0.f, 0.f, 0.f};
#pragma unroll
  for (int s = 0; s < 4; ++s) {
    const unsigned cxs = (unsigned)(((2 * s + h) ^ xx) << 4);
    const f16x8 k0 = *(const f16x8*)(stg + l31 * 128 + cxs);
    const f16x8 k1 = *(const f16x8*)(stg + (l31 + 32) * 128 + cxs);
    n0 = MFMA(k0, qf[s], s == 0 ? zero : n0); n1 = MFMA(k1, qf[s], s == 0 ? zero : n1);
  }
}
DI void ret_qk_decay(f32x16& n0, f32x16& n1, const char* stg, const f16x8 (&qf)[4], int l31, int h, int xx, f32x16& c0, f32x16& c1, const float (&fac)[16], float base, float e32) {
  const f32x16 zero = {0.f, 0.f, 0.f, 0.f, 0.f, 0.f, 0.f, 0.f, 0.f, 0.f, 0.f, 0.f, 0.f, 0.f, 0.f, 0.f};
  const float base1 = base * e32;
#pragma unroll
  for (int s = 0; s < 4; ++s) {
    const unsigned cxs = (unsigned)(((2 * s + h) ^ xx) << 4);
    const f16x8 k0 = *(const f16x8*)(stg + l31 * 128 + cxs);
    const f16x8 k1 = *(const f16x8*)(stg + (l31 + 32) * 128 + cxs);
    n0 = MFMA(k0, qf[s], s == 0 ? zero : n0); n1 = MFMA(k1, qf[s], s == 0 ? zero : n1);
#pragma unroll
    for (int j = 0; j < 4; ++j) { const int r = 4 * s + j; c0[r] *= base * fac[r]; c1[r] *= base1 * fac[r]; }
  }
}
DI void ret_decay(f32x16& c0, f32x16& c1, const float (&fac)[16], float base, float e32) {
  const float base1 = base * e32;
#pragma unroll
  for (int r = 0; r < 16; ++r) { c0[r] *= base * fac[r]; c1[r] *= base1 * fac[r]; }
}
DI void ret_unit(const Params& p, int b, int hr, int tq, char* smem) {
  const int wid = __builtin_amdgcn_readfirstlane(threadIdx.x >> 6);
  int tid_ = threadIdx.x; asm volatile("" : "+v"(tid_)); const int tid = tid_, lane = tid & 63, l31 = lane & 31, h = lane >> 5;
  const int t = 256 * tq + 32 * wid + l31;
  const size_t row = (size_t)b * NT + t;
  f16* Z = (f16*)(p.ws + WS_Z);
  LAS unsigned char* lds = (LAS unsigned char*)smem;
  const unsigned ldsw = (unsigned)wid * 1024u;
  const char* Kb = p.ws + WS_Z + ((size_t)b * NT * ZW + ZC_KR + hr * 64) * 2;
  const char* Vb = p.ws + WS_Z + ((size_t)b * NT * ZW + ZC_VR + hr * 128) * 2;
  const unsigned kvo = dma_voff64(wid, lane, ZW * 2), vvo = dma_voff128(wid, lane, ZW * 2);
  const int ntile = 4 * (tq + 1);
#define RET_ISSUE(n_) do { const int n__ = (n_); LAS unsigned char* st__ = lds + (n__ & 3) * 32768; const size_t ko__ = (size_t)(64 * n__) * ZW * 2; \
    glds16(Kb + ko__ + (size_t)kvo, st__ + ldsw); glds16(Vb + ko__ + (size_t)vvo, st__ + 16384 + ldsw); glds16(Vb + ko__ + (size_t)32 * ZW * 2 + (size_t)vvo, st__ + 16384 + ldsw + 8192); } while (0)
#define RET_STEP(n_) do { ring_wait3(issued - 1 - (n_)); ring_bar(); while (issued <= (n_) + 2 && issued < ntile) { RET_ISSUE(issued); ++issued; } } while (0)
  RET_ISSUE(0); RET_ISSUE(1); RET_ISSUE(2);
  int issued = 3;
  f16x8 qf[4];
  {
    const f16* qrow = Z + row * ZW + ZC_QR + hr * 64 + 8 * h;
#pragma unroll
    for (int s = 0; s < 4; ++s) qf[s] = *(const f16x8*)(qrow + 16 * s);
  }
  const float lg = log2f(1.f - exp2f(-5.f - (float)hr));
  float fac[16];
#pragma unroll
  for (int r = 0; r < 16; ++r) fac[r] = fexp2(-lg * (float)crow(r, h));
  const float e32 = fexp2(-lg * 32.f);
  const int xx = (l31 >> 1) & 7;
  const int q4 = (lane & 15) >> 2, p4 = lane & 3, blk = (lane >> 4) & 1;
  const unsigned sbase = (unsigned)(uintptr_t)smem;
  const unsigned vr0 = sbase + 16384 + 64 * (4 * h + q4) + 16 * ((2 * blk + (p4 >> 1)) ^ (h)) + 8 * (p4 & 1);
  const unsigned vr1 = sbase + 16384 + 64 * (4 * h + q4) + 16 * ((2 * blk + (p4 >> 1)) ^ (2 + h)) + 8 * (p4 & 1);
  f32x16 o[4]; zero_o(o);
  const int mykt = 4 * tq + (wid >> 1);
  const int tlw = 32 * (wid & 1) + l31;
  f32x16 c0, c1, x0, x1;
  RET_STEP(0);
  ret_qk(c0, c1, smem, qf, l31, h, xx);
#define RET_BODY(C0, C1, X0, X1) do { \
    RET_STEP(kt + 1); \
    if (kt <= mykt) { \
      const float base = fexp2(lg * (float)(t - 64 * kt)); \
      if (kt < mykt) ret_qk_decay(X0, X1, smem + ((kt + 1) & 3) * 32768, qf, l31, h, xx, C0, C1, fac, base, e32); \
      else { \
        ret_decay(C0, C1, fac, base, e32); \
        int tlx = tlw - 4 * h; asm volatile("" : "+v"(tlx)); \
        _Pragma("unroll") for (int r = 0; r < 16; ++r) { const int key = crow(r, 0); C0[r] = (key <= tlx) ? C0[r] : 0.f; C1[r] = (key + 32 <= tlx) ? C1[r] : 0.f; } \
      } \
      pv_tile(o, vr0 + (kt & 3) * 32768, vr1 + (kt & 3) * 32768, C0, C1); \
    } } while (0)
  int kt = 0;
  for (; kt + 2 < ntile; kt += 2) { RET_BODY(c0, c1, x0, x1); ++kt; RET_BODY(x0, x1, c0, c1); --kt; }
  if (kt + 1 < ntile) { RET_BODY(c0, c1, x0, x1); c0 = x0; c1 = x1; ++kt; }
  if (kt <= mykt) {
    const float base = fexp2(lg * (float)(t - 64 * kt));
    ret_decay(c0, c1, fac, base, e32);
    int tlx = tlw - 4 * h; asm volatile("" : "+v"(tlx));
#pragma unroll
    for (int r = 0; r < 16; ++r) { const int key = crow(r, 0); c0[r] = (key <= tlx) ? c0[r] : 0.f; c1[r] = (key + 32 <= tlx) ? c1[r] : 0.f; }
    pv_tile(o, vr0 + (kt & 3) * 32768, vr1 + (kt & 3) * 32768, c0, c1);
  }
#undef RET_BODY
#undef RET_STEP
#undef RET_ISSUE
  f16* mp = Z + row * ZW + ZC_GATE + 1024 + hr * 128 + 4 * h;
  const float* gn = p.ret_gn + hr * 128 + 4 * h;
  f16x4 gts[16]; f32x4 gvs[16];
#pragma unroll
  for (int i = 0; i < 16; ++i) { gts[i] = *(const f16x4*)(mp + 32 * (i >> 2) + 8 * (i & 3)); gvs[i] = *(const f32x4*)(gn + 32 * (i >> 2) + 8 * (i & 3)); }
  float s1 = 0.f;
#pragma unroll
  for (int d = 0; d < 4; ++d)
#pragma unroll
    for (int r = 0; r < 16; ++r) s1 += o[d][r];
  s1 = xhalf_sum(s1);
  const float mu = s1 * (1.f / 128.f);
  float s2 = 0.f;
#pragma unroll
  for (int d = 0; d < 4; ++d)
#pragma unroll
    for (int r = 0; r < 16; ++r) { float c = o[d][r] - mu; s2 += c * c; }
  s2 = xhalf_sum(s2);
  const float rstd = rsqrtf(s2 * (1.f / 128.f) + 1e-6f);
#pragma unroll
  for (int d = 0; d < 4; ++d)
#pragma unroll
    for (int gg = 0; gg < 4; ++gg) {
      const f16x4 gt = gts[4 * d + gg]; const f32x4 gv = gvs[4 * d + gg]; f16x4 v;
#pragma unroll
      for (int e = 0; e < 4; ++e) v[e] = (f16)((o[d][4 * gg + e] - mu) * rstd * gv[e] * siluf_((float)gt[e]));
      *(f16x4*)(mp + 32 * d + 8 * gg) = v;
    }
  ring_bar();
}

constexpr int ATTN_UNITS = 288 + 64 + 512 + 128 + 1024;
DI unsigned* attn_dispatch(const Params& p, int u, char* smem) {
  int kind, a0, a1;
  if (u < 256) { kind = 3; a0 = u >> 5; a1 = u & 31; }
  else if (u < 288) { kind = 4; a0 = 0; a1 = u - 256; }
  else if (u < 352) { kind = 6; a0 = (u - 288) & 3; a1 = (u - 288) >> 2; }
  else {
    const int v = u - 352;
    if (v < 512) { kind = 1; a0 = 7 - (v >> 6); a1 = v & 63; }
    else if (v < 640) { const int w = v - 512; kind = 2; a0 = w >> 6; a1 = w & 63; }
    else { const int w = v - 640; kind = 0; a0 = 31 - (w >> 5); a1 = w & 31; }
  }
  unsigned* ctrs = (unsigned*)(p.ws + WS_CTR);
  unsigned* pend = nullptr;
  if (p.dry > 1) { const int kb = (kind == 0) ? 2 : (kind == 1) ? 4 : (kind == 2) ? 8 : 16; if (!(p.dry & kb)) return nullptr; }
  if (kind == 0) nsa_unit(p, a1 >> 1, a1 & 1, a0, smem);
  else if (kind == 1) ret_unit(p, a1 >> 2, a1 & 3, a0, smem);
  else if (kind == 2) mem_unit(p, a1 >> 2, a1 & 3, a0, smem);
  else if (kind == 6) { memkv_unit(p, a1, a0, smem); unit_drain(); pend = ctrs + 80 + a1; }
  else if (kind == 3) { csplit_unit(p, a1 >> 4, a1 & 15, a0, smem); pend = ctrs + 16 + a1; }
  else { cfin_unit(p, a1 >> 4, a1 & 15, smem); pend = ctrs + 64 + (a1 & 15); }
  return pend;
}

DI void phase_attn(const Params& p, char* smem, int ulo, int uhi, int cidx) {
  unsigned* ctr = (unsigned*)(p.ws + WS_CTR) + cidx;
  int* su = (int*)(smem + LDS_IMG + 16);
  unsigned* pend = nullptr;
  int nextu = 0;
  if (threadIdx.x == 0) nextu = ulo + (int)blockIdx.x;
  for (;;) {
    if (threadIdx.x == 0) {
      if (pend) publish_arrive(pend);
      *su = nextu;
    }
    __syncthreads();
    const int u = *su;
    __syncthreads();
    if (u >= uhi) { pend = nullptr; break; }
    if (threadIdx.x == 0) nextu = ulo + (int)gridDim.x + (int)atomicAdd(ctr, 1u);
    pend = attn_dispatch(p, u, smem);
  }
}

DI void phase_final(const Params& p) {
  int tid_ = threadIdx.x; asm volatile("" : "+v"(tid_));
  const int tid = tid_ & 511, lane = tid & 63, wid = __builtin_amdgcn_readfirstlane(tid >> 6);
  const float* PSS = (const float*)(p.ws + WS_PSS);
  const int G = gridDim.x;
  f32x4 g[4];
#pragma unroll
  for (int i = 0; i < 4; ++i) g[i] = *(const f32x4*)(p.norm_post + (i >> 1) * 512 + lane * 8 + 4 * (i & 1));
#define FIN_LOAD(Y, X, S, u_) do { const int row_ = (u_) * 8 + wid; \
    S = (lane < 16) ? PSS[(size_t)row_ * 16 + lane] : 0.f; \
    const f16* yi_ = (const f16*)(p.ws + WS_Y) + (size_t)row_ * 1024; const float* xi_ = p.x + (size_t)row_ * 1024; \
    Y[0] = *(const f16x8*)(yi_ + lane * 8); Y[1] = *(const f16x8*)(yi_ + 512 + lane * 8); \
    _Pragma("unroll") for (int i = 0; i < 4; ++i) X[i] = *(const f32x4*)(xi_ + (i >> 1) * 512 + lane * 8 + 4 * (i & 1)); } while (0)
#define FIN_ROW(Y, X, S, u_) do { float ss_ = S; \
    _Pragma("unroll") for (int o = 8; o >= 1; o >>= 1) ss_ += __shfl_xor(ss_, o); \
    ss_ = __shfl(ss_, 0); \
    const float rstd_ = rsqrtf(ss_ * (1.f / 1024.f) + 1e-6f); \
    float* yo_ = p.out + (size_t)((u_) * 8 + wid) * 1024; \
    _Pragma("unroll") for (int i = 0; i < 4; ++i) { const f16x8& y_ = Y[i >> 1]; const int q_ = i & 1; f32x4 r_; \
      r_[0] = X[i][0] + (float)y_[4 * q_] * rstd_ * g[i][0]; r_[1] = X[i][1] + (float)y_[4 * q_ + 1] * rstd_ * g[i][1]; \
      r_[2] = X[i][2] + (float)y_[4 * q_ + 2] * rstd_ * g[i][2]; r_[3] = X[i][3] + (float)y_[4 * q_ + 3] * rstd_ * g[i][3]; \
      *(f32x4*)(yo_ + (i >> 1) * 512 + lane * 8 + 4 * q_) = r_; } } while (0)
  f16x8 ya[2], yb[2]; f32x4 xa[4], xb[4]; float sa = 0.f, sb = 0.f;
  int u = blockIdx.x;
  if (u < NTOK / 8) FIN_LOAD(ya, xa, sa, u);
  while (u < NTOK / 8) {
    { const int un = u + G; if (un < NTOK / 8) FIN_LOAD(yb, xb, sb, un); FIN_ROW(ya, xa, sa, u); u = un; }
    if (u >= NTOK / 8) break;
    { const int un = u + G; if (un < NTOK / 8) FIN_LOAD(ya, xa, sa, un); FIN_ROW(yb, xb, sb, u); u = un; }
  }
#undef FIN_LOAD
#undef FIN_ROW
}

#define XB_TMO      128
#define XB_XCNT(j)  (256  + 64 * (j))
#define XB_XSUB(j)  (1280 + 64 * (j))
#define XB_XGEN(j)  (2304 + 64 * (j))
#define XB_TOP      3328
#define XB_TOPGEN   3392
#define XCD_BAR_WORDS 3456
#define XB_SPIN_CAP (1u << 22)
DI unsigned xb_ld(unsigned* p) { return __hip_atomic_load(p, __ATOMIC_RELAXED, __HIP_MEMORY_SCOPE_AGENT); }
DI unsigned xb_add(unsigned* p, unsigned v) { return __hip_atomic_fetch_add(p, v, __ATOMIC_RELAXED, __HIP_MEMORY_SCOPE_AGENT); }
DI unsigned xb_xcc_id() { return (unsigned)__builtin_amdgcn_s_getreg((3 << 11) | 20) & 0xFu; }
#define XB_SPIN(cond, bar) do { unsigned _sp = 0; while (cond) { __builtin_amdgcn_s_sleep(1); \
    if ((++_sp & 255u) == 0u) { if (xb_ld(&(bar)[XB_TMO])) break; if (_sp > XB_SPIN_CAP) { atomicAdd(&(bar)[XB_TMO], 1u); break; } } } } while (0)
struct XcdBarrier { unsigned* bar; unsigned x; volatile LAS unsigned* st; };
DI XcdBarrier xcd_barrier_post(unsigned* bar, volatile LAS unsigned* st) {
  XcdBarrier b; b.bar = bar; b.x = xb_xcc_id(); b.st = st;
  if (threadIdx.x == 0) (void)xb_add(&bar[XB_XCNT(b.x)], 1u);
  return b;
}
DI void xcd_barrier_complete(unsigned* bar, unsigned x, unsigned& nloc, unsigned& nx) {
  const unsigned G = gridDim.x * gridDim.y * gridDim.z;
  unsigned sum, cnt, mine, sp = 0u;
  for (;;) {
    sum = 0u; cnt = 0u; mine = 0u;
#pragma unroll
    for (unsigned j = 0; j < 16; ++j) { const unsigned c = xb_ld(&bar[XB_XCNT(j)]); sum += c; cnt += (c > 0u) ? 1u : 0u; mine = (j == x) ? c : mine; }
    if (sum == G) break;
    __builtin_amdgcn_s_sleep(1);
    if ((++sp & 255u) == 0u) { if (xb_ld(&bar[XB_TMO])) break; if (sp > XB_SPIN_CAP) { atomicAdd(&bar[XB_TMO], 1u); break; } }
  }
  nloc = mine > 0u ? mine : 1u; nx = cnt > 0u ? cnt : 1u;
}
DI void xcd_barrier(const XcdBarrier& b) {
  asm volatile("s_waitcnt vmcnt(0)" ::: "memory");
  __syncthreads();
  if (threadIdx.x == 0) {
    unsigned* bar = b.bar;
    __builtin_amdgcn_s_waitcnt(0);
    unsigned nloc = b.st[0], nx = b.st[1];
    if (nloc == 0u) { xcd_barrier_complete(bar, b.x, nloc, nx); b.st[0] = nloc; b.st[1] = nx; }
    const unsigned old = xb_add(&bar[XB_XSUB(b.x)], 1u);
    const unsigned gen = old / nloc;
    if (old + 1u == (gen + 1u) * nloc) {
      __builtin_amdgcn_fence(__ATOMIC_RELEASE, "agent");
      asm volatile("s_waitcnt vmcnt(0)" ::: "memory");
      const unsigned og = xb_add(&bar[XB_TOP], 1u);
      const unsigned tg = og / nx;
      if (og + 1u == (tg + 1u) * nx) xb_add(&bar[XB_TOPGEN], 1u);
      else XB_SPIN(xb_ld(&bar[XB_TOPGEN]) == tg, bar);
      __builtin_amdgcn_fence(__ATOMIC_ACQUIRE, "agent");
      xb_add(&bar[XB_XGEN(b.x)], 1u);
      asm volatile("s_waitcnt vmcnt(0)" ::: "memory");
    } else {
      XB_SPIN(xb_ld(&bar[XB_XGEN(b.x)]) == gen, bar);
      __builtin_amdgcn_fence(__ATOMIC_ACQUIRE, "agent");
      asm volatile("s_waitcnt vmcnt(0)" ::: "memory");
    }
  }
  __syncthreads();
}

template <int PH>
__global__ void __launch_bounds__(512, 2) hybrid_kernel(Params p) {
  __shared__ __attribute__((aligned(16))) char smem[LDS_BYTES];
  if (PH == -1) {
    unsigned* bar = (unsigned*)(p.ws + WS_BAR);
    volatile LAS unsigned* xst = (volatile LAS unsigned*)(smem + LDS_IMG);
    if (threadIdx.x == 0) { xst[0] = 0u; xst[1] = 0u; }
    __syncthreads();
    XcdBarrier xb = xcd_barrier_post(bar, xst);
    phase_prep(p, smem); xcd_barrier(xb);
    phase_gemm1(p, smem); xcd_barrier(xb);
    phase_attn(p, smem, 0, ATTN_UNITS, 0); xcd_barrier(xb);
    phase_gemm2(p, smem); xcd_barrier(xb);
    phase_final(p);
  } else {
    if (PH == 0) phase_prep(p, smem);
    if (PH == 1) phase_gemm1(p, smem);
    if (PH == 3) phase_attn(p, smem, 0, ATTN_UNITS, 0);
    if (PH == 4) phase_gemm2(p, smem);
    if (PH == 5) phase_final(p);
  }
}

extern "C" void kernel_launch(void* const* d_in, const int* in_sizes, int n_in, void* d_out, int out_size, void* d_ws, size_t ws_size, hipStream_t stream) {
  if (ws_size < WS_END) { fprintf(stderr, "kernel_launch: workspace too small: %zu < %zu\n", ws_size, (size_t)WS_END); return; }
  Params p{};
  p.x = (const float*)d_in[0]; p.mem = (const float*)d_in[1]; p.pos = (const int*)d_in[2]; p.norm_pre = (const float*)d_in[3]; p.w_in = (const float*)d_in[4];
  p.cpk = (const float*)d_in[5]; p.w1k = (const float*)d_in[6]; p.w2k = (const float*)d_in[7]; p.cpv = (const float*)d_in[8]; p.w1v = (const float*)d_in[9]; p.w2v = (const float*)d_in[10];
  p.ret_gn = (const float*)d_in[11]; p.mem_norm = (const float*)d_in[12]; p.w_mem_kv = (const float*)d_in[13]; p.w_out = (const float*)d_in[14]; p.norm_post = (const float*)d_in[15];
  p.out = (float*)d_out; p.ws = (char*)d_ws;
#if MEGA
  static int grid_blocks = 0;
  if (!grid_blocks) {
    int dev = 0, cus = 0, per_cu = 0;
    hipGetDevice(&dev); hipDeviceGetAttribute(&cus, hipDeviceAttributeMultiprocessorCount, dev);
    hipOccupancyMaxActiveBlocksPerMultiprocessor(&per_cu, hybrid_kernel<-1>, 512, 0);
    if (per_cu < 1) { fprintf(stderr, "kernel_launch: occupancy query returned %d\n", per_cu); return; }
    grid_blocks = cus;
  }
  (void)hipMemsetAsync(p.ws + WS_CTR, 0, WS_Y - WS_CTR, stream);
  hipLaunchKernelGGL(hybrid_kernel<-1>, dim3(grid_blocks), dim3(512), 0, stream, p);
  hipError_t e = hipGetLastError();
  if (e != hipSuccess) fprintf(stderr, "launch failed: %s (grid %d)\n", hipGetErrorString(e), grid_blocks);
#else
  hipLaunchKernelGGL(hybrid_kernel<0>, dim3(256), dim3(512), 0, stream, p);
  if (PROBE_DUP == 0) hipLaunchKernelGGL(hybrid_kernel<0>, dim3(256), dim3(512), 0, stream, p);
  hipLaunchKernelGGL(hybrid_kernel<1>, dim3(256), dim3(512), 0, stream, p);
  if (PROBE_DUP == 1) hipLaunchKernelGGL(hybrid_kernel<1>, dim3(256), dim3(512), 0, stream, p);
  hipLaunchKernelGGL(hybrid_kernel<3>, dim3(256), dim3(512), 0, stream, p);
  if (PROBE_DUP == 3) { Params q = p; q.dry = PROBE_ATT; (void)hipMemsetAsync(p.ws + WS_CTR, 0, 4, stream); hipLaunchKernelGGL(hybrid_kernel<3>, dim3(256), dim3(512), 0, stream, q); }
  hipLaunchKernelGGL(hybrid_kernel<4>, dim3(256), dim3(512), 0, stream, p);
  if (PROBE_DUP == 4) hipLaunchKernelGGL(hybrid_kernel<4>, dim3(256), dim3(512), 0, stream, p);
  hipLaunchKernelGGL(hybrid_kernel<5>, dim3(256), dim3(512), 0, stream, p);
#endif
}
```

Baseline: 1.130 ms.

## Stage attention Q/gate outputs through LDS, peel GEMM prologue, prefetch residual during barrier

Bundles many unrelated tweaks across the mega-kernel. It uses nontemporal loads for the RMS input, folds the GEMM staging offsets into stride arithmetic, and adds a peeled variant that prefetches an extra tile for the mem-KV units. NSA query loads and gated output writes now go through swizzled LDS so global accesses are coalesced. The second key tile is skipped for early query tiles, unit ordering is remapped, the XCD barrier spins on the top generation directly, and residual rows are prefetched while waiting at the last barrier. The breadth of the change and the new barrier protocol raise correctness risk.

Result: faster. 1.070 ms (-5.3%).

```diff
diff --git a/kernel.hip b/kernel.hip
--- a/kernel.hip
+++ b/kernel.hip
@@ -140,7 +140,7 @@
       const float rstd_ = rsqrtf(ss_ * (1.f / 1024.f) + 1e-6f); \
       _Pragma("unroll") for (int i = 0; i < 4; ++i) { f16x4 o4; o4[0] = (f16)(V[i][0] * rstd_ * gn[i][0]); o4[1] = (f16)(V[i][1] * rstd_ * gn[i][1]); o4[2] = (f16)(V[i][2] * rstd_ * gn[i][2]); o4[3] = (f16)(V[i][3] * rstd_ * gn[i][3]); \
         *(f16x4*)((DST) + i * 256 + lane * 4) = o4; } } while (0)
-#define RMS_LOAD(V, SRC) do { _Pragma("unroll") for (int i = 0; i < 4; ++i) V[i] = *(const f32x4*)((SRC) + i * 256 + lane * 4); } while (0)
+#define RMS_LOAD(V, SRC) do { _Pragma("unroll") for (int i = 0; i < 4; ++i) V[i] = __builtin_nontemporal_load((const f32x4*)((SRC) + i * 256 + lane * 4)); } while (0)
   {
     f32x4 gn[4];
 #pragma unroll
@@ -369,21 +369,22 @@
 }
 struct GUnit { const char* A; const char* B; int bmode, seg, pm, pn; };
 
-template <class Sched, class Epi>
+template <bool PEEL, class Sched, class Epi>
 DI void gemm_stream(LAS unsigned char* lds, int K, long lda, long ldb, const Sched& S, const Epi& E) {
   int tid_ = threadIdx.x; asm volatile("" : "+v"(tid_));
   const int tid = tid_ & 511, wid = __builtin_amdgcn_readfirstlane(tid >> 6), lane = tid & 63, wr = wid >> 2, wc = wid & 3, fr = lane & 15, fq = lane >> 4;
   const int nt = K / 64;
-  unsigned voffA[2], voffB0[2], voffB1[2];
-#pragma unroll
-  for (int i = 0; i < 2; ++i) { int R_, C_; stage_rc(tid * 16 + i * 8192, R_, C_); voffA[i] = (unsigned)(R_ * lda + C_ * 2); }
+  unsigned voffA, voffB; long stepB, halfB;
+  const long stepA = 64 * lda;
+  { int R_, C_; stage_rc(tid * 16, R_, C_); voffA = (unsigned)(R_ * lda + C_ * 2); }
   const size_t kstep = 128, hstepA = (size_t)128 * lda;
   const unsigned ldsw = (unsigned)wid * 1024u;
   const int aoff = lds_byte(wr * 64 + fr, fq * 8), boff = lds_byte(wc * 32 + fr, fq * 8);
 #define GS_SA(b, h) (((b) * 2 + (h)) * HTB)
 #define GS_SB(b, h) ((4 + (b) * 2 + (h)) * HTB)
-#define GS_STAGE(bufoff, gbase, voff) do { _Pragma("unroll") for (int _i = 0; _i < 2; ++_i) \
-    __builtin_amdgcn_global_load_lds((const unsigned*)((const char*)(gbase) + (voff)[_i]), (LAS unsigned*)(lds + (bufoff) + ldsw + _i * 8192), 16, 0, 0); } while (0)
+#define GS_STAGE(bufoff, gbase, voff, step) do { \
+    __builtin_amdgcn_global_load_lds((const unsigned*)((const char*)(gbase) + (voff)), (LAS unsigned*)(lds + (bufoff) + ldsw), 16, 0, 0); \
+    __builtin_amdgcn_global_load_lds((const unsigned*)((const char*)(gbase) + (step) + (voff)), (LAS unsigned*)(lds + (bufoff) + ldsw + 8192), 16, 0, 0); } while (0)
 #define GS_LDA(dst, b, h) do { _Pragma("unroll") for (int m = 0; m < 4; ++m) _Pragma("unroll") for (int k = 0; k < 2; ++k) dst[m][k] = *(const LAS f16x8*)(lds + GS_SA(b, h) + aoff + m * 2048 + k * 1024); } while (0)
 #define GS_LDB(dst, b, h) do { _Pragma("unroll") for (int n = 0; n < 2; ++n) _Pragma("unroll") for (int k = 0; k < 2; ++k) dst[n][k] = *(const LAS f16x8*)(lds + GS_SB(b, h) + boff + n * 2048 + k * 1024); } while (0)
 #define GS_MMA(ai, bj, At, Bt) do { __builtin_amdgcn_s_setprio(1); _Pragma("unroll") for (int m = 0; m < 4; ++m) _Pragma("unroll") for (int n = 0; n < 2; ++n) _Pragma("unroll") for (int k = 0; k < 2; ++k) \
@@ -392,8 +393,8 @@
 #define GS_WAIT_L(n) asm volatile("s_waitcnt lgkmcnt(" #n ")" ::: "memory")
 #define GS_BAR __builtin_amdgcn_s_barrier()
 #define GS_SCHED __builtin_amdgcn_sched_barrier(0)
-#define GS_SETB(mode) do { int tq_ = threadIdx.x; asm volatile("" : "+v"(tq_)); _Pragma("unroll") for (int _i = 0; _i < 2; ++_i) { int R_, C_; stage_rc(tq_ * 16 + _i * 8192, R_, C_); \
-    voffB0[_i] = (unsigned)(brow_of(mode, 0, R_) * ldb + C_ * 2); voffB1[_i] = (unsigned)(brow_of(mode, 1, R_) * ldb + C_ * 2); } } while (0)
+#define GS_SETB(mode) do { int tq_ = threadIdx.x; asm volatile("" : "+v"(tq_)); int R_, C_; stage_rc(tq_ * 16, R_, C_); \
+    voffB = (unsigned)(brow_of(mode, 0, R_) * ldb + C_ * 2); stepB = ((mode) == 2 ? 128 : 64) * ldb; halfB = ((mode) == 2 ? 32 : 128) * ldb; } while (0)
   GUnit cur, nxt; int ui = 0;
   if (!S.next(0, cur)) return;
   f32x4 acc[2][2][4][2];
@@ -404,40 +405,57 @@
 #pragma unroll
       for (int m = 0; m < 4; ++m)
 #pragma unroll
-        for (int n = 0; n < 2; ++n) acc[a][b][m][n] = (f32x4){0.f, 0.f, 0.f, 0.f};
+        for (int n = 0; n < 2; ++n) { acc[a][b][m][n] = (f32x4){0.f, 0.f, 0.f, 0.f}; asm volatile("" : "+v"(acc[a][b][m][n])); }
   f16x8 At[4][2], B0[2][2], B1[2][2];
   const char* cA = cur.A; const char* cB = cur.B;
   GS_SETB(cur.bmode);
-  GS_STAGE(GS_SB(0, 0), cB, voffB0); GS_STAGE(GS_SA(0, 0), cA, voffA); GS_STAGE(GS_SB(0, 1), cB, voffB1); GS_STAGE(GS_SA(0, 1), cA + hstepA, voffA);
+  GS_STAGE(GS_SB(0, 0), cB, voffB, stepB); GS_STAGE(GS_SA(0, 0), cA, voffA, stepA); GS_STAGE(GS_SB(0, 1), (cB) + halfB, voffB, stepB); GS_STAGE(GS_SA(0, 1), cA + hstepA, voffA, stepA);
   if (wr == 1) GS_BAR;
   GS_WAIT_V(4); GS_BAR;
-  GS_STAGE(GS_SB(1, 0), cB + kstep, voffB0); GS_STAGE(GS_SA(1, 0), cA + kstep, voffA); GS_STAGE(GS_SB(1, 1), cB + kstep, voffB1);
-  GS_WAIT_V(6); GS_BAR;
+  GS_STAGE(GS_SB(1, 0), cB + kstep, voffB, stepB); GS_STAGE(GS_SA(1, 0), cA + kstep, voffA, stepA); GS_STAGE(GS_SB(1, 1), (cB + kstep) + halfB, voffB, stepB);
+  if (PEEL) { GS_STAGE(GS_SA(1, 1), cA + kstep + hstepA, voffA, stepA); GS_WAIT_V(0); } else GS_WAIT_V(6);
+  GS_BAR;
   for (;;) {
     const bool has_next = S.next(ui + 1, nxt);
     const char* nA = has_next ? nxt.A : cA; const char* nB = has_next ? nxt.B : cB;
-    for (int t = 0; t < nt; t += 2) {
-      const bool last = (t == nt - 2);
-      const char* a1 = cA + (size_t)(t + 1) * kstep;
-      const char* a2 = last ? nA : cA + (size_t)(t + 2) * kstep; const char* b2 = last ? nB : cB + (size_t)(t + 2) * kstep;
-      const char* a3 = a2 + kstep; const char* b3 = b2 + kstep;
-      if (last && has_next) GS_SETB(nxt.bmode);
-      GS_LDB(B0, 0, 0); GS_SCHED; GS_LDA(At, 0, 0); GS_STAGE(GS_SA(1, 1), a1 + hstepA, voffA);
-      GS_WAIT_L(8); GS_BAR; GS_WAIT_L(0); GS_MMA(0, 0, At, B0); GS_BAR; GS_SCHED;
-      GS_LDB(B1, 0, 1); GS_STAGE(GS_SB(0, 0), b2, voffB0);
-      GS_BAR; GS_WAIT_L(0); GS_MMA(0, 1, At, B1); GS_BAR;
-      GS_LDA(At, 0, 1); GS_STAGE(GS_SA(0, 0), a2, voffA);
-      GS_BAR; GS_WAIT_L(0); GS_MMA(1, 0, At, B0); GS_BAR; GS_SCHED;
-      GS_STAGE(GS_SB(0, 1), b2, voffB1);
-      GS_WAIT_V(6); GS_BAR; GS_MMA(1, 1, At, B1); GS_BAR;
-      GS_LDB(B0, 1, 0); GS_SCHED; GS_LDA(At, 1, 0); GS_STAGE(GS_SA(0, 1), a2 + hstepA, voffA);
-      GS_WAIT_L(8); GS_BAR; GS_WAIT_L(0); GS_MMA(0, 0, At, B0); GS_BAR; GS_SCHED;
-      GS_LDB(B1, 1, 1); GS_STAGE(GS_SB(1, 0), b3, voffB0);
-      GS_BAR; GS_WAIT_L(0); GS_MMA(0, 1, At, B1); GS_BAR;
-      GS_LDA(At, 1, 1); GS_STAGE(GS_SA(1, 0), a3, voffA);
-      GS_BAR; GS_WAIT_L(0); GS_MMA(1, 0, At, B0); GS_BAR; GS_SCHED;
-      GS_STAGE(GS_SB(1, 1), b3, voffB1);
-      GS_WAIT_V(6); GS_BAR; GS_MMA(1, 1, At, B1); GS_BAR;
+#define GS_TRIP(t, EARLY) do { \
+      const bool last = (t == nt - 2); \
+      const char* a1 = cA + (size_t)(t + 1) * kstep; \
+      const char* a2 = last ? nA : cA + (size_t)(t + 2) * kstep; const char* b2 = last ? nB : cB + (size_t)(t + 2) * kstep; \
+      const char* a3 = a2 + kstep; const char* b3 = b2 + kstep; \
+      if (last && has_next) GS_SETB(nxt.bmode);            \
+        \
+      GS_LDB(B0, 0, 0); GS_SCHED; GS_LDA(At, 0, 0); if (!(EARLY)) GS_STAGE(GS_SA(1, 1), a1 + hstepA, voffA, stepA); \
+      GS_WAIT_L(8); GS_BAR; GS_WAIT_L(0); GS_MMA(0, 0, At, B0); GS_BAR; GS_SCHED; \
+        \
+      GS_LDB(B1, 0, 1); GS_STAGE(GS_SB(0, 0), b2, voffB, stepB); \
+      GS_BAR; GS_WAIT_L(0); GS_MMA(0, 1, At, B1); GS_BAR; \
+        \
+      GS_LDA(At, 0, 1); GS_STAGE(GS_SA(0, 0), a2, voffA, stepA); \
+      GS_BAR; GS_WAIT_L(0); GS_MMA(1, 0, At, B0); GS_BAR; GS_SCHED; \
+        \
+      GS_STAGE(GS_SB(0, 1), (b2) + halfB, voffB, stepB); \
+      if (!(EARLY)) GS_WAIT_V(6); GS_BAR; GS_MMA(1, 1, At, B1); GS_BAR; \
+        \
+      GS_LDB(B0, 1, 0); GS_SCHED; GS_LDA(At, 1, 0); GS_STAGE(GS_SA(0, 1), a2 + hstepA, voffA, stepA); \
+      GS_WAIT_L(8); GS_BAR; GS_WAIT_L(0); GS_MMA(0, 0, At, B0); GS_BAR; GS_SCHED; \
+        \
+      GS_LDB(B1, 1, 1); GS_STAGE(GS_SB(1, 0), b3, voffB, stepB); \
+      GS_BAR; GS_WAIT_L(0); GS_MMA(0, 1, At, B1); GS_BAR; \
+        \
+      GS_LDA(At, 1, 1); GS_STAGE(GS_SA(1, 0), a3, voffA, stepA); \
+      GS_BAR; GS_WAIT_L(0); GS_MMA(1, 0, At, B0); GS_BAR; GS_SCHED; \
+        \
+      GS_STAGE(GS_SB(1, 1), (b3) + halfB, voffB, stepB); \
+      GS_WAIT_V(6); GS_BAR; GS_MMA(1, 1, At, B1); GS_BAR; \
+     \
+    } while (0)
+    if (PEEL) { GS_TRIP(0, 1); for (int t = 2; t < nt; t += 2) { GS_TRIP(t, 0); } }
+    else { for (int t = 0; t < nt; t += 2) { GS_TRIP(t, 0); } }
+#undef GS_TRIP
+    if (PEEL && has_next) {
+      GS_STAGE(GS_SA(1, 1), nA + kstep + hstepA, voffA, stepA);
+      GS_WAIT_V(0);
     }
     E(acc, cur, wr, wc, fr, fq);
     if (!has_next) break;
@@ -448,7 +466,7 @@
 #pragma unroll
         for (int m = 0; m < 4; ++m)
 #pragma unroll
-          for (int n = 0; n < 2; ++n) acc[a][b][m][n] = (f32x4){0.f, 0.f, 0.f, 0.f};
+          for (int n = 0; n < 2; ++n) { acc[a][b][m][n] = (f32x4){0.f, 0.f, 0.f, 0.f}; asm volatile("" : "+v"(acc[a][b][m][n])); }
     cur = nxt; cA = nA; cB = nB; ++ui;
   }
   GS_WAIT_V(0);
@@ -597,7 +615,7 @@
 DI void phase_gemm1(const Params& p, char* smem) {
   Sched1 S; S.H = (const char*)p.out; S.W = p.ws + WS_WINT; S.MEMN = p.ws + WS_MEMN; S.WMEM = p.ws + WS_WMEMT; S.b = blockIdx.x; S.G = gridDim.x;
   Epi1 E; E.Z = (f16*)(p.ws + WS_Z); E.KVM = (f16*)(p.ws + WS_KVM); E.GATES = (float*)(p.ws + WS_GATES); E.ROT = (const float*)(p.ws + WS_ROT);
-  gemm_stream((LAS unsigned char*)smem, 1024, 2048, 2048, S, E);
+  gemm_stream<false>((LAS unsigned char*)smem, 1024, 2048, 2048, S, E);
 }
 
 struct SchedOne {
@@ -607,7 +625,7 @@
 DI void memkv_unit(const Params& p, int mt, int nt, char* smem) {
   SchedOne S; S.A = p.ws + WS_MEMN + (size_t)mt * 256 * 2048; S.B = p.ws + WS_WMEMT + (size_t)nt * 256 * 2048; S.pm = mt; S.pn = nt;
   Epi1 E; E.Z = (f16*)(p.ws + WS_Z); E.KVM = (f16*)(p.ws + WS_KVM); E.GATES = (float*)(p.ws + WS_GATES); E.ROT = (const float*)(p.ws + WS_ROT);
-  gemm_stream((LAS unsigned char*)smem, 1024, 2048, 2048, S, E);
+  gemm_stream<true>((LAS unsigned char*)smem, 1024, 2048, 2048, S, E);
 }
 
 struct Sched2 {
@@ -647,7 +665,7 @@
 DI void phase_gemm2(const Params& p, char* smem) {
   Sched2 S; S.A = p.ws + WS_Z + (size_t)ZC_GATE * 2; S.W = p.ws + WS_WOUTT; S.b = blockIdx.x; S.G = gridDim.x;
   Epi2 E; E.Y = (f16*)(p.ws + WS_Y); E.PSS = (float*)(p.ws + WS_PSS);
-  gemm_stream((LAS unsigned char*)smem, 2048, (long)ZW * 2, 4096, S, E);
+  gemm_stream<false>((LAS unsigned char*)smem, 2048, (long)ZW * 2, 4096, S, E);
 }
 
 struct KCmpS { int k0; DI long operator()(int kt) const { const int k = kt + k0; return (long)(k >> 1) * ZW + (k & 1) * 64; } };
@@ -982,10 +1000,15 @@
     else if (n__ < 3 + qt) { const size_t ko__ = (size_t)(64 * (qt - (n__ - 2))) * ZW * 2; dma_kv128(st__, ldsw, Zb + ko__ + cKs * 2, Zb + ko__ + cVs * 2, zvo, ZW * 2); } \
     else { const size_t ko__ = (size_t)(64 * (qt - (n__ - 3 - qt))) * ZW * 2; dma_kv128(st__, ldsw, Zb + ko__ + cKw * 2, Zb + ko__ + cVw * 2, zvo, ZW * 2); } } while (0)
   f16x8 qf[8];
+  LAS unsigned char* qst = lds + (unsigned)(2 + (wid >> 2)) * 32768u + (unsigned)(wid & 3) * 8192u;
   {
-    const char* qrow = Zc + (size_t)((row * ZW + ZC_QN + head * 128 + 8 * h) * 2u);
-#pragma unroll
-    for (int s = 0; s < 8; ++s) qf[s] = *(const f16x8*)(qrow + 32 * s);
+    const unsigned qsrc0 = ((unsigned)(b * NT + 64 * qt + 8 * wid) * (unsigned)ZW + (unsigned)(ZC_QN + 4 * g * 128)) * 2u;
+    const int hc = lane >> 4, jc = lane & 15;
+#pragma unroll
+    for (int i = 0; i < 8; ++i) {
+      const unsigned kq = (unsigned)(((i & 3) << 2) | hc);
+      glds16(Zc + (size_t)(qsrc0 + (unsigned)i * (unsigned)(ZW * 2) + (((unsigned)hc * 16u + ((unsigned)jc ^ kq)) << 4)), qst + i * 1024);
+    }
   }
   f32x4 rt[4];
   { const float* rp = (const float*)(p.ws + WS_ROT) + (size_t)row * 96 + 16 * h;
@@ -993,9 +1016,8 @@
     for (int i = 0; i < 4; ++i) rt[i] = *(const f32x4*)(rp + 4 * i); }
   float g0, g1, g2;
   { const float* gp = (const float*)(p.ws + WS_GATES) + (size_t)(row * 24u + head); g0 = gp[0]; g1 = gp[8]; g2 = gp[16]; }
-  NSA_ISSUE(2);
   wait_count((unsigned*)(p.ws + WS_CTR) + 64 + b, 2u);
-  NSA_ISSUE(0); NSA_ISSUE(1);
+  NSA_ISSUE(0); if (qt >= 16) NSA_ISSUE(1);
   int issued = 3;
   const unsigned kbe = 2048 * (l31 >> 3) + 64 * (l31 & 7) + 16 * ((h) ^ ((l31 >> 2) & 3));
   const unsigned kbo = 2048 * (l31 >> 3) + 64 * (l31 & 7) + 16 * ((2 + h) ^ ((l31 >> 2) & 3));
@@ -1007,7 +1029,17 @@
   f32x16 o[4];
   unsigned selmask;
   {
-    ring_wait4(0); ring_bar();
+    ring_wait4(0);
+    {
+      const int tok_l = l31 >> 2;
+      const unsigned kq = (unsigned)(((tok_l & 3) << 2) | rr);
+      const unsigned qb = (unsigned)tok_l * 1024u + (unsigned)rr * 256u;
+#pragma unroll
+      for (int s = 0; s < 8; ++s) qf[s] = *(const LAS f16x8*)(qst + qb + ((((unsigned)(2 * s + h)) ^ kq) << 4));
+      asm volatile("s_waitcnt lgkmcnt(0)" ::: "memory");
+    }
+    ring_bar();
+    NSA_ISSUE(2);
     {
 #pragma unroll
       for (int e = 0; e < 8; ++e) {
@@ -1022,7 +1054,11 @@
     }
     f32x16 c0, c1, c2, c3;
     qk128(c0, c1, smem, qf, kbe, kbo);
-    qk128(c2, c3, smem + 32768, qf, kbe, kbo);
+    if (qt >= 16) qk128(c2, c3, smem + 32768, qf, kbe, kbo);
+    else {
+#pragma unroll
+      for (int r = 0; r < 16; ++r) { c2[r] = 0.f; c3[r] = 0.f; }
+    }
     const int nmax = (t - 31) >> 4;
     float mx = NEG;
 #pragma unroll
@@ -1094,7 +1130,7 @@
     }
     zero_o(o);
     pv_tile(o, vr0, vr1, c0, c1);
-    pv_tile(o, vr0 + 32768, vr1 + 32768, c2, c3);
+    if (qt >= 16) pv_tile(o, vr0 + 32768, vr1 + 32768, c2, c3);
 #pragma unroll
     for (int d = 0; d < 4; ++d)
 #pragma unroll
@@ -1152,8 +1188,8 @@
         *(f16x8*)(otg + (2 * d + g2_) * 8192) = v;
       }
   }
-  f16* mp = (f16*)(Zc + (size_t)((row * ZW + ZC_GATE + head * 128 + 4 * h) * 2u));
-  f16x8 pvs[8]; f16x4 gts[16];
+  const unsigned grow0 = ((unsigned)(b * NT + 64 * qt + 8 * wid) * (unsigned)ZW + (unsigned)(ZC_GATE + 4 * g * 128)) * 2u + (unsigned)lane * 16u;
+  f16x8 pvs[8]; f16x8 gts[8];
   l = 0.f; zero_o(o);
   {
     const int na = 3 + qt, nb = NTILE - 1;
@@ -1187,26 +1223,44 @@
 #pragma unroll
     for (int i = 0; i < 8; ++i) pvs[i] = *(const f16x8*)(otg + i * 8192);
 #pragma unroll
-    for (int i = 0; i < 16; ++i) gts[i] = *(const f16x4*)(mp + 32 * (i >> 2) + 8 * (i & 3));
+    for (int i = 0; i < 8; ++i) gts[i] = *(const f16x8*)(Zc + (size_t)(grow0 + (unsigned)i * (unsigned)(ZW * 2)));
     { float ps; exp_only(c0, c1, m, ps); l += ps; pv_tile(o, vr0 + (nb & 3) * 32768, vr1 + (nb & 3) * 32768, c0, c1); }
   }
 #undef NSA_STEP
 #undef NSA_ISSUE
   const float scw = g2 / xhalf_sum(l);
-#pragma unroll
-  for (int d = 0; d < 4; ++d)
-#pragma unroll
-    for (int g2_ = 0; g2_ < 2; ++g2_) {
-      const f16x8 pv = pvs[2 * d + g2_];
-#pragma unroll
-      for (int q = 0; q < 2; ++q) {
-        const int gg = 2 * g2_ + q;
-        const f16x4 gt = gts[4 * d + gg]; f16x4 v;
-#pragma unroll
-        for (int e = 0; e < 4; ++e) v[e] = (f16)(((float)pv[4 * q + e] + scw * o[d][4 * gg + e]) * siluf_((float)gt[e]));
-        *(f16x4*)(mp + 32 * d + 8 * gg) = v;
-      }
-    }
+  {
+    LAS unsigned char* stg = lds + (unsigned)((NTILE + (wid >> 2)) & 3) * 32768u + (unsigned)(wid & 3) * 8192u;
+    const int tok_l = l31 >> 2;
+    const unsigned k4 = (unsigned)((((tok_l & 1) << 2) | rr) << 4);
+    const unsigned wb = ((unsigned)tok_l * 1024u + (unsigned)rr * 256u + (unsigned)h * 8u) ^ k4;
+#pragma unroll
+    for (int d = 0; d < 4; ++d)
+#pragma unroll
+      for (int g2_ = 0; g2_ < 2; ++g2_) {
+        const f16x8 pv = pvs[2 * d + g2_];
+#pragma unroll
+        for (int q = 0; q < 2; ++q) {
+          const int gg = 2 * g2_ + q;
+          f16x4 v;
+#pragma unroll
+          for (int e = 0; e < 4; ++e) v[e] = (f16)((float)pv[4 * q + e] + scw * o[d][4 * gg + e]);
+          *(LAS f16x4*)(stg + (wb ^ (unsigned)((4 * d + gg) << 4))) = v;
+        }
+      }
+    asm volatile("s_waitcnt lgkmcnt(0)" ::: "memory");
+    __builtin_amdgcn_wave_barrier();
+    const int hc = lane >> 4, jc = lane & 15;
+#pragma unroll
+    for (int i = 0; i < 8; ++i) {
+      const unsigned ra = (unsigned)i * 1024u + (unsigned)hc * 256u + (((unsigned)jc ^ (unsigned)(((i & 1) << 2) | hc)) << 4);
+      const f16x8 f = *(const LAS f16x8*)(stg + ra);
+      const f16x8 gt = gts[i]; f16x8 v;
+#pragma unroll
+      for (int e = 0; e < 8; ++e) v[e] = (f16)((float)f[e] * siluf_((float)gt[e]));
+      *(f16x8*)(Zc + (size_t)(grow0 + (unsigned)i * (unsigned)(ZW * 2))) = v;
+    }
+  }
   ring_bar();
 }
 
@@ -1221,10 +1275,10 @@
   const unsigned kvo = dma_voff128(wid, lane, 2048);
   const size_t row0 = (size_t)b * NT + 1024 * half + 32 * wid + l31;
   wait_count((unsigned*)(p.ws + WS_CTR) + 80 + b, 4u);
-  f16x8 qa[8], qb[8];
-#define MEM_QLOAD(Q, i_) do { const f16* qrow = Z + (row0 + 256 * (i_)) * ZW + ZC_QM + hm * 128 + 8 * h; \
-    _Pragma("unroll") for (int s = 0; s < 8; ++s) Q[s] = *(const f16x8*)(qrow + 16 * s); } while (0)
-  MEM_QLOAD(qa, 0);
+  f16x8 qf[8];
+#define MEM_QLOAD(i_) do { const f16* qrow = Z + (row0 + 256 * (i_)) * ZW + ZC_QM + hm * 128 + 8 * h; \
+    _Pragma("unroll") for (int s = 0; s < 8; ++s) qf[s] = *(const f16x8*)(qrow + 16 * s); } while (0)
+  MEM_QLOAD(0);
 #pragma unroll
   for (int i = 0; i < 4; ++i) dma_kv128(lds + i * 32768, ldsw, Kb + (size_t)(64 * i) * 2048, Vb + (size_t)(64 * i) * 2048, kvo, 2048);
   const unsigned kbe = 2048 * (l31 >> 3) + 64 * (l31 & 7) + 16 * ((h) ^ ((l31 >> 2) & 3));
@@ -1235,29 +1289,61 @@
   const unsigned vr1 = sbase + 16384 + 64 * (4 * h + q4) + 16 * ((2 * blk + (p4 >> 1)) ^ (2 + h)) + 8 * (p4 & 1);
   asm volatile("s_waitcnt vmcnt(0)" ::: "memory");
   ring_bar();
-#define MEM_QTILE(Q, QN, i_) do { \
-    f16* mp = Z + (row0 + 256 * (i_)) * ZW + ZC_GATE + 1536 + hm * 128 + 4 * h; \
-    f16x4 gts[16]; \
-    _Pragma("unroll") for (int i = 0; i < 16; ++i) gts[i] = *(const f16x4*)(mp + 32 * (i >> 2) + 8 * (i & 3)); \
-    if ((i_) + 1 < 4) MEM_QLOAD(QN, (i_) + 1); \
-    f32x16 o[4]; zero_o(o); \
-    float m = NEG, l = 0.f; \
-    _Pragma("unroll 1") for (int kt = 0; kt < 4; ++kt) { \
-      f32x16 p0, p1; \
-      qk128(p0, p1, smem + kt * 32768, Q, kbe, kbo); \
-      osm_step(p0, p1, m, l, o); \
-      pv_tile(o, vr0 + kt * 32768, vr1 + kt * 32768, p0, p1); \
-    } \
-    const float inv = 1.f / xhalf_sum(l); \
-    _Pragma("unroll") for (int d = 0; d < 4; ++d) \
-      _Pragma("unroll") for (int gg = 0; gg < 4; ++gg) { \
-        const f16x4 gt = gts[4 * d + gg]; f16x4 v; \
-        _Pragma("unroll") for (int e = 0; e < 4; ++e) v[e] = (f16)(o[d][4 * gg + e] * inv * siluf_((float)gt[e])); \
-        *(f16x4*)(mp + 32 * d + 8 * gg) = v; \
-      } } while (0)
 #pragma unroll 1
-  for (int i2 = 0; i2 < 4; i2 += 2) { MEM_QTILE(qa, qb, i2); MEM_QTILE(qb, qa, i2 + 1); }
-#undef MEM_QTILE
+  for (int i = 0; i < 4; ++i) {
+    f32x16 o[4]; zero_o(o);
+    float m, l = 0.f;
+    f32x16 c0, c1, x0, x1;
+    qk128(c0, c1, smem, qf, kbe, kbo);
+    m = rowmax32(c0, c1);
+#define MEM_STEP(C0, C1, X0, X1, n_) do { float ps, pmn; \
+      qk_exp(X0, X1, smem + ((n_) + 1) * 32768, qf, kbe, kbo, C0, C1, m, ps); l += ps; \
+      pv_max(o, vr0 + (n_) * 32768, vr1 + (n_) * 32768, C0, C1, X0, X1, pmn); \
+      pmn = xhalf_max(pmn); osm_decide(pmn, m, l, o); } while (0)
+    MEM_STEP(c0, c1, x0, x1, 0);
+    MEM_STEP(x0, x1, c0, c1, 1);
+    MEM_STEP(c0, c1, x0, x1, 2);
+#undef MEM_STEP
+    const unsigned grow0 = ((unsigned)(b * NT + 1024 * half + 256 * i + 32 * wid + (lane >> 4)) * (unsigned)ZW + (unsigned)(ZC_GATE + 1536 + hm * 128 + 8 * (lane & 15))) * 2u;
+    f16x8 gts[8];
+#pragma unroll
+    for (int j = 0; j < 8; ++j) gts[j] = *(const f16x8*)((const char*)Z + (size_t)(grow0 + (unsigned)(4 * j) * (unsigned)(ZW * 2)));
+    if (i + 1 < 4) MEM_QLOAD(i + 1);
+    { float ps; exp_only(x0, x1, m, ps); l += ps; pv_tile(o, vr0 + 3 * 32768, vr1 + 3 * 32768, x0, x1); }
+    const float inv = 1.f / xhalf_sum(l);
+    {
+      LAS unsigned char* stg = lds + 131072u + (unsigned)wid * 2048u;
+      const unsigned wb = ((unsigned)(l31 & 7) * 256u + (unsigned)h * 8u) ^ ((unsigned)(l31 & 7) << 4);
+      const int rc = lane >> 4, jc = lane & 15;
+#pragma unroll
+      for (int pz = 0; pz < 4; ++pz) {
+        if ((l31 >> 3) == pz) {
+#pragma unroll
+          for (int d = 0; d < 4; ++d)
+#pragma unroll
+            for (int gg = 0; gg < 4; ++gg) {
+              f16x4 v;
+#pragma unroll
+              for (int e = 0; e < 4; ++e) v[e] = (f16)(o[d][4 * gg + e] * inv);
+              *(LAS f16x4*)(stg + (wb ^ (unsigned)((4 * d + gg) << 4))) = v;
+            }
+        }
+        asm volatile("s_waitcnt lgkmcnt(0)" ::: "memory");
+        __builtin_amdgcn_wave_barrier();
+#pragma unroll
+        for (int ii = 0; ii < 2; ++ii) {
+          const int rl = 4 * ii + rc;
+          const f16x8 f = *(const LAS f16x8*)(stg + (unsigned)rl * 256u + (((unsigned)jc ^ (unsigned)rl) << 4));
+          const f16x8 gt = gts[2 * pz + ii]; f16x8 v;
+#pragma unroll
+          for (int e = 0; e < 8; ++e) v[e] = (f16)((float)f[e] * siluf_((float)gt[e]));
+          *(f16x8*)((char*)Z + (size_t)(grow0 + (unsigned)(8 * pz + 4 * ii) * (unsigned)(ZW * 2))) = v;
+        }
+        asm volatile("s_waitcnt lgkmcnt(0)" ::: "memory");
+        __builtin_amdgcn_wave_barrier();
+      }
+    }
+  }
 #undef MEM_QLOAD
   ring_bar();
 }
@@ -1344,6 +1430,10 @@
   int kt = 0;
   for (; kt + 2 < ntile; kt += 2) { RET_BODY(c0, c1, x0, x1); ++kt; RET_BODY(x0, x1, c0, c1); --kt; }
   if (kt + 1 < ntile) { RET_BODY(c0, c1, x0, x1); c0 = x0; c1 = x1; ++kt; }
+  const unsigned grow0 = ((unsigned)(b * NT + 256 * tq + 32 * wid + (lane >> 4)) * (unsigned)ZW + (unsigned)(ZC_GATE + 1024 + hr * 128 + 8 * (lane & 15))) * 2u;
+  f16x8 gts[8];
+#pragma unroll
+  for (int i = 0; i < 8; ++i) gts[i] = *(const f16x8*)((const char*)Z + (size_t)(grow0 + (unsigned)(4 * i) * (unsigned)(ZW * 2)));
   if (kt <= mykt) {
     const float base = fexp2(lg * (float)(t - 64 * kt));
     ret_decay(c0, c1, fac, base, e32);
@@ -1355,11 +1445,10 @@
 #undef RET_BODY
 #undef RET_STEP
 #undef RET_ISSUE
-  f16* mp = Z + row * ZW + ZC_GATE + 1024 + hr * 128 + 4 * h;
   const float* gn = p.ret_gn + hr * 128 + 4 * h;
-  f16x4 gts[16]; f32x4 gvs[16];
-#pragma unroll
-  for (int i = 0; i < 16; ++i) { gts[i] = *(const f16x4*)(mp + 32 * (i >> 2) + 8 * (i & 3)); gvs[i] = *(const f32x4*)(gn + 32 * (i >> 2) + 8 * (i & 3)); }
+  f32x4 gvs[16];
+#pragma unroll
+  for (int i = 0; i < 16; ++i) gvs[i] = *(const f32x4*)(gn + 32 * (i >> 2) + 8 * (i & 3));
   float s1 = 0.f;
 #pragma unroll
   for (int d = 0; d < 4; ++d)
@@ -1374,15 +1463,31 @@
     for (int r = 0; r < 16; ++r) { float c = o[d][r] - mu; s2 += c * c; }
   s2 = xhalf_sum(s2);
   const float rstd = rsqrtf(s2 * (1.f / 128.f) + 1e-6f);
-#pragma unroll
-  for (int d = 0; d < 4; ++d)
-#pragma unroll
-    for (int gg = 0; gg < 4; ++gg) {
-      const f16x4 gt = gts[4 * d + gg]; const f32x4 gv = gvs[4 * d + gg]; f16x4 v;
-#pragma unroll
-      for (int e = 0; e < 4; ++e) v[e] = (f16)((o[d][4 * gg + e] - mu) * rstd * gv[e] * siluf_((float)gt[e]));
-      *(f16x4*)(mp + 32 * d + 8 * gg) = v;
-    }
+  {
+    LAS unsigned char* stg = lds + (unsigned)(wid >> 2) * 32768u + (unsigned)(wid & 3) * 8192u;
+    const unsigned wb = ((unsigned)l31 * 256u + (unsigned)h * 8u) ^ ((unsigned)(l31 & 15) << 4);
+#pragma unroll
+    for (int d = 0; d < 4; ++d)
+#pragma unroll
+      for (int gg = 0; gg < 4; ++gg) {
+        const f32x4 gv = gvs[4 * d + gg]; f16x4 v;
+#pragma unroll
+        for (int e = 0; e < 4; ++e) v[e] = (f16)((o[d][4 * gg + e] - mu) * rstd * gv[e]);
+        *(LAS f16x4*)(stg + (wb ^ (unsigned)((4 * d + gg) << 4))) = v;
+      }
+    asm volatile("s_waitcnt lgkmcnt(0)" ::: "memory");
+    __builtin_amdgcn_wave_barrier();
+    const int rc = lane >> 4, jc = lane & 15;
+#pragma unroll
+    for (int i = 0; i < 8; ++i) {
+      const int rl = 4 * i + rc;
+      const f16x8 f = *(const LAS f16x8*)(stg + (unsigned)rl * 256u + (((unsigned)jc ^ (unsigned)(rl & 15)) << 4));
+      const f16x8 gt = gts[i]; f16x8 v;
+#pragma unroll
+      for (int e = 0; e < 8; ++e) v[e] = (f16)((float)f[e] * siluf_((float)gt[e]));
+      *(f16x8*)((char*)Z + (size_t)(grow0 + (unsigned)(4 * i) * (unsigned)(ZW * 2))) = v;
+    }
+  }
   ring_bar();
 }
 
@@ -1394,8 +1499,8 @@
   else if (u < 352) { kind = 6; a0 = (u - 288) & 3; a1 = (u - 288) >> 2; }
   else {
     const int v = u - 352;
-    if (v < 512) { kind = 1; a0 = 7 - (v >> 6); a1 = v & 63; }
-    else if (v < 640) { const int w = v - 512; kind = 2; a0 = w >> 6; a1 = w & 63; }
+    if (v < 512) { kind = 1; a0 = 7 - ((v >> 3) & 7); a1 = (v >> 6) * 8 + (v & 7); }
+    else if (v < 640) { const int w = v - 512; kind = 2; a0 = w & 1; a1 = w >> 1; }
     else { const int w = v - 640; kind = 0; a0 = 31 - (w >> 5); a1 = w & 31; }
   }
   unsigned* ctrs = (unsigned*)(p.ws + WS_CTR);
@@ -1430,31 +1535,46 @@
   }
 }
 
-DI void phase_final(const Params& p) {
+struct FinPre { f32x4 x0[4]; };
+DI void fin_prefetch(const Params& p, FinPre& fp) {
+  int tid_ = threadIdx.x; asm volatile("" : "+v"(tid_));
+  const int lane = tid_ & 63, wid = __builtin_amdgcn_readfirstlane((tid_ & 511) >> 6);
+  const float* xi_ = p.x + (size_t)((int)blockIdx.x * 8 + wid) * 1024;
+#pragma unroll
+  for (int i = 0; i < 4; ++i) fp.x0[i] = *(const f32x4*)(xi_ + i * 256 + lane * 4);
+}
+template <bool PRE>
+DI void phase_final(const Params& p, const FinPre& fp) {
   int tid_ = threadIdx.x; asm volatile("" : "+v"(tid_));
   const int tid = tid_ & 511, lane = tid & 63, wid = __builtin_amdgcn_readfirstlane(tid >> 6);
   const float* PSS = (const float*)(p.ws + WS_PSS);
   const int G = gridDim.x;
   f32x4 g[4];
 #pragma unroll
-  for (int i = 0; i < 4; ++i) g[i] = *(const f32x4*)(p.norm_post + (i >> 1) * 512 + lane * 8 + 4 * (i & 1));
+  for (int i = 0; i < 4; ++i) g[i] = *(const f32x4*)(p.norm_post + i * 256 + lane * 4);
 #define FIN_LOAD(Y, X, S, u_) do { const int row_ = (u_) * 8 + wid; \
     S = (lane < 16) ? PSS[(size_t)row_ * 16 + lane] : 0.f; \
     const f16* yi_ = (const f16*)(p.ws + WS_Y) + (size_t)row_ * 1024; const float* xi_ = p.x + (size_t)row_ * 1024; \
-    Y[0] = *(const f16x8*)(yi_ + lane * 8); Y[1] = *(const f16x8*)(yi_ + 512 + lane * 8); \
-    _Pragma("unroll") for (int i = 0; i < 4; ++i) X[i] = *(const f32x4*)(xi_ + (i >> 1) * 512 + lane * 8 + 4 * (i & 1)); } while (0)
+    _Pragma("unroll") for (int i = 0; i < 4; ++i) { Y[i] = *(const f16x4*)(yi_ + i * 256 + lane * 4); X[i] = *(const f32x4*)(xi_ + i * 256 + lane * 4); } } while (0)
 #define FIN_ROW(Y, X, S, u_) do { float ss_ = S; \
     _Pragma("unroll") for (int o = 8; o >= 1; o >>= 1) ss_ += __shfl_xor(ss_, o); \
     ss_ = __shfl(ss_, 0); \
     const float rstd_ = rsqrtf(ss_ * (1.f / 1024.f) + 1e-6f); \
     float* yo_ = p.out + (size_t)((u_) * 8 + wid) * 1024; \
-    _Pragma("unroll") for (int i = 0; i < 4; ++i) { const f16x8& y_ = Y[i >> 1]; const int q_ = i & 1; f32x4 r_; \
-      r_[0] = X[i][0] + (float)y_[4 * q_] * rstd_ * g[i][0]; r_[1] = X[i][1] + (float)y_[4 * q_ + 1] * rstd_ * g[i][1]; \
-      r_[2] = X[i][2] + (float)y_[4 * q_ + 2] * rstd_ * g[i][2]; r_[3] = X[i][3] + (float)y_[4 * q_ + 3] * rstd_ * g[i][3]; \
-      *(f32x4*)(yo_ + (i >> 1) * 512 + lane * 8 + 4 * q_) = r_; } } while (0)
-  f16x8 ya[2], yb[2]; f32x4 xa[4], xb[4]; float sa = 0.f, sb = 0.f;
+    _Pragma("unroll") for (int i = 0; i < 4; ++i) { const f16x4 y_ = Y[i]; f32x4 r_; \
+      r_[0] = X[i][0] + (float)y_[0] * rstd_ * g[i][0]; r_[1] = X[i][1] + (float)y_[1] * rstd_ * g[i][1]; \
+      r_[2] = X[i][2] + (float)y_[2] * rstd_ * g[i][2]; r_[3] = X[i][3] + (float)y_[3] * rstd_ * g[i][3]; \
+      *(f32x4*)(yo_ + i * 256 + lane * 4) = r_; } } while (0)
+  f16x4 ya[4], yb[4]; f32x4 xa[4], xb[4]; float sa = 0.f, sb = 0.f;
   int u = blockIdx.x;
-  if (u < NTOK / 8) FIN_LOAD(ya, xa, sa, u);
+  if (u < NTOK / 8) {
+    if (PRE && wid != 0) {
+      const int row_ = u * 8 + wid; sa = (lane < 16) ? PSS[(size_t)row_ * 16 + lane] : 0.f;
+      const f16* yi_ = (const f16*)(p.ws + WS_Y) + (size_t)row_ * 1024;
+#pragma unroll
+      for (int i = 0; i < 4; ++i) { ya[i] = *(const f16x4*)(yi_ + i * 256 + lane * 4); xa[i] = fp.x0[i]; }
+    } else FIN_LOAD(ya, xa, sa, u);
+  }
   while (u < NTOK / 8) {
     { const int un = u + G; if (un < NTOK / 8) FIN_LOAD(yb, xb, sb, un); FIN_ROW(ya, xa, sa, u); u = un; }
     if (u >= NTOK / 8) break;
@@ -1496,9 +1616,12 @@
   }
   nloc = mine > 0u ? mine : 1u; nx = cnt > 0u ? cnt : 1u;
 }
-DI void xcd_barrier(const XcdBarrier& b) {
+struct XbNone { DI void operator()() const {} };
+template <class F>
+DI void xcd_barrier(const XcdBarrier& b, const F& during) {
   asm volatile("s_waitcnt vmcnt(0)" ::: "memory");
   __syncthreads();
+  if (threadIdx.x >= 64) during();
   if (threadIdx.x == 0) {
     unsigned* bar = b.bar;
     __builtin_amdgcn_s_waitcnt(0);
@@ -1514,16 +1637,16 @@
       if (og + 1u == (tg + 1u) * nx) xb_add(&bar[XB_TOPGEN], 1u);
       else XB_SPIN(xb_ld(&bar[XB_TOPGEN]) == tg, bar);
       __builtin_amdgcn_fence(__ATOMIC_ACQUIRE, "agent");
-      xb_add(&bar[XB_XGEN(b.x)], 1u);
       asm volatile("s_waitcnt vmcnt(0)" ::: "memory");
     } else {
-      XB_SPIN(xb_ld(&bar[XB_XGEN(b.x)]) == gen, bar);
+      XB_SPIN(xb_ld(&bar[XB_TOPGEN]) == gen, bar);
       __builtin_amdgcn_fence(__ATOMIC_ACQUIRE, "agent");
       asm volatile("s_waitcnt vmcnt(0)" ::: "memory");
     }
   }
   __syncthreads();
 }
+DI void xcd_barrier(const XcdBarrier& b) { xcd_barrier(b, XbNone()); }
 
 template <int PH>
 __global__ void __launch_bounds__(512, 2) hybrid_kernel(Params p) {
@@ -1537,14 +1660,18 @@
     phase_prep(p, smem); xcd_barrier(xb);
     phase_gemm1(p, smem); xcd_barrier(xb);
     phase_attn(p, smem, 0, ATTN_UNITS, 0); xcd_barrier(xb);
-    phase_gemm2(p, smem); xcd_barrier(xb);
-    phase_final(p);
+    phase_gemm2(p, smem);
+    FinPre fp;
+#pragma unroll
+    for (int i = 0; i < 4; ++i) fp.x0[i] = (f32x4){0.f, 0.f, 0.f, 0.f};
+    xcd_barrier(xb, [&]() { fin_prefetch(p, fp); });
+    phase_final<true>(p, fp);
   } else {
     if (PH == 0) phase_prep(p, smem);
     if (PH == 1) phase_gemm1(p, smem);
     if (PH == 3) phase_attn(p, smem, 0, ATTN_UNITS, 0);
     if (PH == 4) phase_gemm2(p, smem);
-    if (PH == 5) phase_final(p);
+    if (PH == 5) { FinPre fp; phase_final<false>(p, fp); }
   }
 }
 
```
